# Kernel optimization log

Measured on AMD Instinct MI355X. Metric: run time of the kernel, lower is better.

## Reference

```python
"""One post-norm (DeepNorm) hybrid decoder layer: a macaron pair of half-step SwiGLU FFNs
surrounding a Griffin-style gated merge of three parallel token mixers.

Branches, all reading the same post-normalised residual stream and fed by one combined
input projection:
  A. multi-head latent attention (low-rank compressed q and kv, decoupled shared rotary key)
  B. forgetting attention (FoX): causal softmax with a data-dependent cumulative log-forget bias
  C. cross-attention into BATCH x 256 memory tokens

Inputs:  x (BATCH, SEQ, D_MODEL) f32, mem (BATCH, 256, D_MODEL) f32, positions (BATCH, SEQ) int32,
         per-layer parameters stacked along a leading DEPTH axis.
Output:  (BATCH, SEQ, D_MODEL)
"""
import jax, jax.numpy as jnp
from jax import lax
import numpy as np

D_MODEL = 1024
BATCH = 4
SEQ = 8192
DEPTH = 1

MEM_LEN = 256
MLA_HEADS = 8
MLA_NOPE_DIM = 64
MLA_ROPE_DIM = 32
MLA_V_DIM = 64
MLA_Q_LORA = 384
MLA_KV_LORA = 256
FOX_HEADS = 8
FOX_HEAD_DIM = 64
MEM_HEADS = 4
MEM_HEAD_DIM = 128
N_BRANCHES = 3
D_FF = 2816
BLOCK_Q = 128
ROPE_THETA = 10000.0
LN_EPS = 1e-5
RMS_EPS = 1e-6
DEEPNORM_ALPHA = (2.0 * DEPTH) ** 0.25
DEEPNORM_BETA = (8.0 * DEPTH) ** -0.25
MLA_W = MLA_HEADS * MLA_V_DIM
FOX_W = FOX_HEADS * FOX_HEAD_DIM
MEM_W = MEM_HEADS * MEM_HEAD_DIM
IN_COLS = MLA_Q_LORA + MLA_KV_LORA + MLA_ROPE_DIM + 3 * FOX_W + FOX_HEADS + MEM_W + N_BRANCHES * D_MODEL


def layer_norm(x, g, b):
    xf = x.astype(jnp.float32)
    mu = jnp.mean(xf, axis=-1, keepdims=True)
    var = jnp.mean(jnp.square(xf - mu), axis=-1, keepdims=True)
    y = (xf - mu) * lax.rsqrt(var + LN_EPS)
    return (y * g.astype(jnp.float32) + b.astype(jnp.float32)).astype(x.dtype)


def rms_norm(x, g):
    xf = x.astype(jnp.float32)
    y = xf * lax.rsqrt(jnp.mean(jnp.square(xf), axis=-1, keepdims=True) + RMS_EPS)
    return (y * g.astype(jnp.float32)).astype(x.dtype)


def apply_rope(x, positions):
    half = x.shape[-1] // 2
    inv_freq = ROPE_THETA ** (-jnp.arange(half, dtype=jnp.float32) / half)
    ang = positions.astype(jnp.float32)[..., None] * inv_freq
    cos = jnp.cos(ang)[:, :, None, :].astype(x.dtype)
    sin = jnp.sin(ang)[:, :, None, :].astype(x.dtype)
    x1, x2 = x[..., :half], x[..., half:]
    return jnp.concatenate([x1 * cos - x2 * sin, x2 * cos + x1 * sin], axis=-1)


def swiglu_ffn(x, w_in, w_down):
    a, b = jnp.split(x @ w_in, 2, axis=-1)
    return (jax.nn.silu(a) * b) @ w_down


def causal_block_attention(q, k, v, scale, fcum=None):
    """Causal softmax attention swept over BLOCK_Q-query blocks.
    q, k: (B, H, S, Dk); v: (B, H, S, Dv); fcum: optional (B, H, S) float32 cumulative
    log forget gates F, adding F[t] - F[s] = sum_{s<j<=t} log f_j to logit[t, s]."""
    b, h, s, dk = q.shape
    dv = v.shape[-1]
    nb = s // BLOCK_Q
    q_blocks = q.reshape(b, h, nb, BLOCK_Q, dk).transpose(2, 0, 1, 3, 4)
    key_pos = jnp.arange(s)
    xs = (jnp.arange(nb), q_blocks)
    if fcum is not None:
        xs = xs + (fcum.reshape(b, h, nb, BLOCK_Q).transpose(2, 0, 1, 3),)

    def attend_block(blk):
        i, q_i = blk[0], blk[1]
        logits = jnp.einsum('bhqd,bhkd->bhqk', q_i, k, preferred_element_type=jnp.float32) * scale
        if fcum is not None:
            logits = logits + (blk[2][..., :, None] - fcum[..., None, :])
        q_pos = i * BLOCK_Q + jnp.arange(BLOCK_Q)
        causal = key_pos[None, :] <= q_pos[:, None]
        logits = jnp.where(causal, logits, -jnp.inf)
        p = jax.nn.softmax(logits, axis=-1)
        return jnp.einsum('bhqk,bhkd->bhqd', p.astype(v.dtype), v)

    out = lax.map(attend_block, xs)
    return out.transpose(1, 2, 0, 3, 4).reshape(b, h, s, dv)


def hybrid_mixer(h, mem, positions, w_in, b_gate, mla_q_norm, mla_w_uq, mla_kv_norm, mla_w_ukv,
                 fox_b_f, mem_w_kv, w_br_mla, w_br_fox, w_br_mem, w_out):
    B, S, _ = h.shape
    sizes = (MLA_Q_LORA, MLA_KV_LORA, MLA_ROPE_DIM, FOX_W, FOX_W, FOX_W, FOX_HEADS, MEM_W)
    splits = np.cumsum(sizes).tolist()
    proj = h @ w_in
    c_q, c_kv, k_pe, fq, fk, fv, f_logit, mq, gates = jnp.split(proj, splits, axis=-1)

    q = (rms_norm(c_q, mla_q_norm) @ mla_w_uq).reshape(B, S, MLA_HEADS, MLA_NOPE_DIM + MLA_ROPE_DIM)
    q = jnp.concatenate([q[..., :MLA_NOPE_DIM], apply_rope(q[..., MLA_NOPE_DIM:], positions)], axis=-1)
    kv = (rms_norm(c_kv, mla_kv_norm) @ mla_w_ukv).reshape(B, S, MLA_HEADS, MLA_NOPE_DIM + MLA_V_DIM)
    k_nope, v_mla = kv[..., :MLA_NOPE_DIM], kv[..., MLA_NOPE_DIM:]
    k_rope = apply_rope(k_pe[:, :, None, :], positions)
    k = jnp.concatenate([k_nope, jnp.broadcast_to(k_rope, (B, S, MLA_HEADS, MLA_ROPE_DIM))], axis=-1)
    o_mla = causal_block_attention(q.transpose(0, 2, 1, 3), k.transpose(0, 2, 1, 3),
                                   v_mla.transpose(0, 2, 1, 3),
                                   (MLA_NOPE_DIM + MLA_ROPE_DIM) ** -0.5)
    o_mla = o_mla.transpose(0, 2, 1, 3).reshape(B, S, MLA_W)

    log_f = jax.nn.log_sigmoid((f_logit + fox_b_f).astype(jnp.float32))
    fcum = jnp.cumsum(log_f, axis=1).transpose(0, 2, 1)
    to_heads = lambda t: t.reshape(B, S, FOX_HEADS, FOX_HEAD_DIM).transpose(0, 2, 1, 3)
    o_fox = causal_block_attention(to_heads(fq), to_heads(fk), to_heads(fv),
                                   FOX_HEAD_DIM ** -0.5, fcum)
    o_fox = o_fox.transpose(0, 2, 1, 3).reshape(B, S, FOX_W)

    mk, mv = jnp.split(mem @ mem_w_kv, 2, axis=-1)
    mk = mk.reshape(B, MEM_LEN, MEM_HEADS, MEM_HEAD_DIM)
    mv = mv.reshape(B, MEM_LEN, MEM_HEADS, MEM_HEAD_DIM)
    mqh = mq.reshape(B, S, MEM_HEADS, MEM_HEAD_DIM)
    m_logits = jnp.einsum('bshd,bmhd->bhsm', mqh, mk, preferred_element_type=jnp.float32) * MEM_HEAD_DIM ** -0.5
    m_p = jax.nn.softmax(m_logits, axis=-1).astype(mv.dtype)
    o_mem = jnp.einsum('bhsm,bmhd->bshd', m_p, mv).reshape(B, S, MEM_W)

    g = jax.nn.sigmoid(gates + b_gate).reshape(B, S, N_BRANCHES, D_MODEL)
    merged = (g[:, :, 0] * (o_mla @ w_br_mla)
              + g[:, :, 1] * (o_fox @ w_br_fox)
              + g[:, :, 2] * (o_mem @ w_br_mem))
    return merged @ w_out


def setup_inputs(seed: int = 0) -> dict:
    key = jax.random.key(seed)
    ks = jax.random.split(key, 32)
    L = DEPTH

    def nrm(k, shape, scale):
        return jax.random.normal(k, shape, jnp.float32) * scale

    x = nrm(ks[0], (BATCH, SEQ, D_MODEL), 1.0)
    mem = nrm(ks[1], (BATCH, MEM_LEN, D_MODEL), 1.0)
    start = jax.random.randint(ks[2], (BATCH, 1), 0, 1024, dtype=jnp.int32)
    positions = (start + jnp.arange(SEQ, dtype=jnp.int32)[None, :]).astype(jnp.int32)
    return {
        "x": x,
        "mem": mem,
        "positions": positions,
        "ln1_g": 1.0 + nrm(ks[3], (L, D_MODEL), 0.02),
        "ln1_b": nrm(ks[4], (L, D_MODEL), 0.02),
        "ffn1_w_in": nrm(ks[5], (L, D_MODEL, 2 * D_FF), D_MODEL ** -0.5),
        "ffn1_w_down": nrm(ks[6], (L, D_FF, D_MODEL), D_FF ** -0.5 * DEEPNORM_BETA),
        "w_in": nrm(ks[7], (L, D_MODEL, IN_COLS), D_MODEL ** -0.5),
        "b_gate": nrm(ks[8], (L, N_BRANCHES * D_MODEL), 0.01),
        "mla_q_norm": 1.0 + nrm(ks[9], (L, MLA_Q_LORA), 0.02),
        "mla_w_uq": nrm(ks[10], (L, MLA_Q_LORA, MLA_HEADS * (MLA_NOPE_DIM + MLA_ROPE_DIM)), MLA_Q_LORA ** -0.5),
        "mla_kv_norm": 1.0 + nrm(ks[11], (L, MLA_KV_LORA), 0.02),
        "mla_w_ukv": nrm(ks[12], (L, MLA_KV_LORA, MLA_HEADS * (MLA_NOPE_DIM + MLA_V_DIM)), MLA_KV_LORA ** -0.5),
        "fox_b_f": 2.0 + nrm(ks[13], (L, FOX_HEADS), 0.5),
        "mem_w_kv": nrm(ks[14], (L, D_MODEL, 2 * MEM_W), D_MODEL ** -0.5),
        "w_br_mla": nrm(ks[15], (L, MLA_W, D_MODEL), MLA_W ** -0.5),
        "w_br_fox": nrm(ks[16], (L, FOX_W, D_MODEL), FOX_W ** -0.5),
        "w_br_mem": nrm(ks[17], (L, MEM_W, D_MODEL), MEM_W ** -0.5),
        "w_out": nrm(ks[18], (L, D_MODEL, D_MODEL), D_MODEL ** -0.5 * DEEPNORM_BETA),
        "ln2_g": 1.0 + nrm(ks[19], (L, D_MODEL), 0.02),
        "ln2_b": nrm(ks[20], (L, D_MODEL), 0.02),
        "ffn2_w_in": nrm(ks[21], (L, D_MODEL, 2 * D_FF), D_MODEL ** -0.5),
        "ffn2_w_down": nrm(ks[22], (L, D_FF, D_MODEL), D_FF ** -0.5 * DEEPNORM_BETA),
        "ln3_g": 1.0 + nrm(ks[23], (L, D_MODEL), 0.02),
        "ln3_b": nrm(ks[24], (L, D_MODEL), 0.02),
    }


def reference(x, mem, positions, ln1_g, ln1_b, ffn1_w_in, ffn1_w_down, w_in, b_gate,
              mla_q_norm, mla_w_uq, mla_kv_norm, mla_w_ukv, fox_b_f, mem_w_kv,
              w_br_mla, w_br_fox, w_br_mem, w_out, ln2_g, ln2_b,
              ffn2_w_in, ffn2_w_down, ln3_g, ln3_b):
    for l in range(DEPTH):
        x = layer_norm(DEEPNORM_ALPHA * x + 0.5 * swiglu_ffn(x, ffn1_w_in[l], ffn1_w_down[l]),
                       ln1_g[l], ln1_b[l])
        mix = hybrid_mixer(x, mem, positions, w_in[l], b_gate[l], mla_q_norm[l], mla_w_uq[l],
                           mla_kv_norm[l], mla_w_ukv[l], fox_b_f[l], mem_w_kv[l],
                           w_br_mla[l], w_br_fox[l], w_br_mem[l], w_out[l])
        x = layer_norm(DEEPNORM_ALPHA * x + mix, ln2_g[l], ln2_b[l])
        x = layer_norm(DEEPNORM_ALPHA * x + 0.5 * swiglu_ffn(x, ffn2_w_in[l], ffn2_w_down[l]),
                       ln3_g[l], ln3_b[l])
    return x
```

## Files before the change

### kernel.hip

```cpp
#include <hip/hip_runtime.h>
#include <hip/hip_cooperative_groups.h>
#include <cstdio>
#include <cstdint>
#include <cmath>
namespace cg = cooperative_groups;
namespace pg8 {
#define PG8_LAS __attribute__((address_space(3)))
typedef unsigned short bf16_t;
typedef short bf16x8 __attribute__((ext_vector_type(8)));
typedef float f32x4 __attribute__((ext_vector_type(4)));
typedef unsigned u32x4 __attribute__((ext_vector_type(4)));
constexpr int BM = 256, BK = 64, HALF = 128, HTB = HALF * BK * 2  , STAGE_BYTES = 8 * HTB, NXCD = 8, WGM = 8;

__host__ __device__ __forceinline__ int lds_byte(int r, int c) { const int st = (r >> 4) * 2 + (c >> 5), rr = r & 15, cc = c & 31, ob = rr * 64 + cc * 2; return st * 1024 + (ob ^ (((ob >> 9) & 1) << 5)); }
__host__ __device__ __forceinline__ void stage_rc(int b, int& R, int& C) { const int st = b / 1024, sb = b % 1024, swz = sb ^ (((sb >> 9) & 1) << 5); R = (st >> 1) * 16 + swz / 64; C = (st & 1) * 32 + (swz % 64) / 2; }
__host__ __device__ __forceinline__ int perm32(int rho) { const int n = rho >> 4, i = rho & 15; return 8 * (i >> 2) + 4 * n + (i & 3); }

struct Unit { int pm, pn, am, bn, seg; };
struct Gemm { const bf16_t* A; const bf16_t* Bt; int M, N, K; };

struct StaticOrder {
    int nM, nN, nwg, G, c;
    __host__ __device__ void init(int M, int N, int G_, int c_) { nM = M / BM; nN = N / BM; nwg = nM * nN; G = G_; c = c_; }
    __host__ __device__ bool next(int i, Unit& u) const {
        const long L = (long)i * G + c; if (L >= nwg) return false;
        int wgid = (int)L; { const int q = nwg / NXCD, r = nwg % NXCD, xcd = wgid % NXCD, off = wgid / NXCD; wgid = (xcd < r ? xcd * (q + 1) : r * (q + 1) + (xcd - r) * q) + off; }
        const int nig = WGM * nN, gid = wgid / nig, fm = gid * WGM, gsz = (nM - fm) < WGM ? (nM - fm) : WGM;
        u.pm = fm + ((wgid % nig) % gsz); u.pn = (wgid % nig) / gsz; u.am = u.pm; u.bn = u.pn; u.seg = 0; return true;
    }
};

__device__ __forceinline__ unsigned cvt_pk_bf16(float lo, float hi) { unsigned r; asm volatile("v_cvt_pk_bf16_f32 %0, %1, %2" : "=v"(r) : "v"(lo), "v"(hi)); return r; }
typedef float f32x2 __attribute__((ext_vector_type(2)));
template <class Epi, class Sched, bool ALIGN_EPI = false, bool SP2 = true>
__device__ __forceinline__ void gemm_phase(PG8_LAS unsigned char* lds, const Gemm g, const Sched& S, const Epi& E) {
    int tid_ = threadIdx.x; asm volatile("" : "+v"(tid_));
    const int tid = tid_, wid = __builtin_amdgcn_readfirstlane(tid >> 6), lane = tid & 63, wr = wid >> 2, wc = wid & 3, fr = lane & 15, fq = lane >> 4;
    const int K = g.K, nt = K / BK;
    unsigned voffA[2], voffB[2];
#pragma unroll
    for (int i = 0; i < 2; ++i) { int R, C; stage_rc(tid * 16 + i * 8192, R, C); const int Rb = Epi::PERM ? ((R & ~31) + perm32(R & 31)) : R;
        voffA[i] = (unsigned)(R * K + C) * 2u; voffB[i] = (unsigned)(Rb * K + C) * 2u; }
    const size_t kstep = (size_t)(BK * 2);
    const size_t hstep = (size_t)HALF * K * 2;
    const size_t tstep = 2 * hstep;
    const unsigned ldsw = (unsigned)wid * 1024u;
    const int aoff = lds_byte(wr * 64 + fr, fq * 8), boff = lds_byte(wc * 32 + fr, fq * 8);
#define PG8_SA(b, h) (((b) * 2 + (h)) * HTB)
#define PG8_SB(b, h) ((4 + (b) * 2 + (h)) * HTB)
#define PG8_STAGE(bufoff, gbase, voff) do { _Pragma("unroll") for (int _i = 0; _i < 2; ++_i) \
        __builtin_amdgcn_global_load_lds((const unsigned*)((const char*)(gbase) + (voff)[_i]), (PG8_LAS unsigned*)(lds + (bufoff) + ldsw + _i * 8192), 16, 0, 0); } while (0)
#define PG8_LDA(dst, b, h) do { _Pragma("unroll") for (int m = 0; m < 4; ++m) _Pragma("unroll") for (int k = 0; k < 2; ++k) dst[m][k] = *(const PG8_LAS bf16x8*)(lds + PG8_SA(b, h) + aoff + m * 2048 + k * 1024); } while (0)
#define PG8_LDB(dst, b, h) do { _Pragma("unroll") for (int n = 0; n < 2; ++n) _Pragma("unroll") for (int k = 0; k < 2; ++k) dst[n][k] = *(const PG8_LAS bf16x8*)(lds + PG8_SB(b, h) + boff + n * 2048 + k * 1024); } while (0)
#define PG8_MMA(ai, bj, At, Bt) do { __builtin_amdgcn_s_setprio(1); _Pragma("unroll") for (int m = 0; m < 4; ++m) _Pragma("unroll") for (int n = 0; n < 2; ++n) _Pragma("unroll") for (int k = 0; k < 2; ++k) \
        acc[ai][bj][m][n] = __builtin_amdgcn_mfma_f32_16x16x32_bf16(Bt[n][k], At[m][k], acc[ai][bj][m][n], 0, 0, 0); __builtin_amdgcn_s_setprio(0); } while (0)
#define PG8_WAIT_V(n) asm volatile("s_waitcnt vmcnt(" #n ")" ::: "memory")
#define PG8_WAIT_L(n) asm volatile("s_waitcnt lgkmcnt(" #n ")" ::: "memory")
#define PG8_BAR __builtin_amdgcn_s_barrier()
#define PG8_SCHED __builtin_amdgcn_sched_barrier(0)
    Unit cur, nxt; int ui = 0;
    if (!S.next(0, cur)) return;
    f32x4 acc[2][2][4][2];
#pragma unroll
    for (int a = 0; a < 2; ++a)
#pragma unroll
        for (int b = 0; b < 2; ++b)
#pragma unroll
            for (int m = 0; m < 4; ++m)
#pragma unroll
                for (int n = 0; n < 2; ++n) acc[a][b][m][n] = (f32x4){0.f, 0.f, 0.f, 0.f};
    bf16x8 At[4][2], B0[2][2], B1[2][2];
    const char* cA = (const char*)g.A + (size_t)cur.am * tstep; const char* cB = (const char*)g.Bt + (size_t)cur.bn * tstep;
    if constexpr (SP2) {
        PG8_STAGE(PG8_SB(0, 0), cB, voffB); PG8_STAGE(PG8_SB(0, 1), cB + hstep, voffB); PG8_STAGE(PG8_SA(0, 0), cA, voffA); PG8_STAGE(PG8_SA(0, 1), cA + hstep, voffA);
        if (wr == 1) PG8_BAR;
        PG8_WAIT_V(2); PG8_BAR;
        PG8_STAGE(PG8_SB(1, 0), cB + kstep, voffB); PG8_STAGE(PG8_SA(1, 0), cA + kstep, voffA); PG8_STAGE(PG8_SB(1, 1), cB + hstep + kstep, voffB);
        PG8_WAIT_V(6); PG8_BAR;
    } else {
        PG8_STAGE(PG8_SB(0, 0), cB, voffB); PG8_STAGE(PG8_SA(0, 0), cA, voffA); PG8_STAGE(PG8_SB(0, 1), cB + hstep, voffB); PG8_STAGE(PG8_SA(0, 1), cA + hstep, voffA);
        if (wr == 1) PG8_BAR;
        PG8_WAIT_V(4); PG8_BAR;
        PG8_STAGE(PG8_SB(1, 0), cB + kstep, voffB); PG8_STAGE(PG8_SA(1, 0), cA + kstep, voffA); PG8_STAGE(PG8_SB(1, 1), cB + hstep + kstep, voffB);
        PG8_WAIT_V(6); PG8_BAR;
    }
    for (;;) {
        const bool has_next = S.next(ui + 1, nxt);
        const char* nA = has_next ? (const char*)g.A + (size_t)nxt.am * tstep : cA; const char* nB = has_next ? (const char*)g.Bt + (size_t)nxt.bn * tstep : cB;
#pragma nounroll
        for (int t = 0; t < nt; t += 2) {
            const bool last = (t == nt - 2);
            const char* a1 = cA + (size_t)(t + 1) * kstep;
            const char* a2 = last ? nA : cA + (size_t)(t + 2) * kstep; const char* b2 = last ? nB : cB + (size_t)(t + 2) * kstep;
            const char* a3 = a2 + kstep; const char* b3 = b2 + kstep;
            if constexpr (SP2) {
            PG8_LDB(B0, 0, 0); PG8_LDB(B1, 0, 1); PG8_SCHED; PG8_LDA(At, 0, 0); PG8_STAGE(PG8_SA(1, 1), a1 + hstep, voffA);
            PG8_WAIT_V(8); PG8_WAIT_L(0); PG8_BAR; PG8_MMA(0, 0, At, B0); PG8_MMA(0, 1, At, B1); PG8_BAR; PG8_SCHED;
            PG8_LDA(At, 0, 1); PG8_STAGE(PG8_SB(0, 0), b2, voffB); PG8_STAGE(PG8_SB(0, 1), b2 + hstep, voffB); PG8_STAGE(PG8_SA(0, 0), a2, voffA);
            PG8_WAIT_V(8); PG8_WAIT_L(0); PG8_BAR; PG8_MMA(1, 0, At, B0); PG8_MMA(1, 1, At, B1); PG8_BAR; PG8_SCHED;
            PG8_LDB(B0, 1, 0); PG8_LDB(B1, 1, 1); PG8_SCHED; PG8_LDA(At, 1, 0); PG8_STAGE(PG8_SA(0, 1), a2 + hstep, voffA);
            PG8_WAIT_V(8); PG8_WAIT_L(0); PG8_BAR; PG8_MMA(0, 0, At, B0); PG8_MMA(0, 1, At, B1); PG8_BAR; PG8_SCHED;
            PG8_LDA(At, 1, 1); PG8_STAGE(PG8_SB(1, 0), b3, voffB); PG8_STAGE(PG8_SB(1, 1), b3 + hstep, voffB); PG8_STAGE(PG8_SA(1, 0), a3, voffA);
            PG8_WAIT_V(8); PG8_WAIT_L(0); PG8_BAR; PG8_MMA(1, 0, At, B0); PG8_MMA(1, 1, At, B1); PG8_BAR; PG8_SCHED;
            } else {
            PG8_LDB(B0, 0, 0); PG8_SCHED; PG8_LDA(At, 0, 0); PG8_STAGE(PG8_SA(1, 1), a1 + hstep, voffA);
            PG8_WAIT_L(8); PG8_BAR; PG8_WAIT_L(0); PG8_MMA(0, 0, At, B0); PG8_BAR; PG8_SCHED;
            PG8_LDB(B1, 0, 1); PG8_STAGE(PG8_SB(0, 0), b2, voffB);
            PG8_BAR; PG8_WAIT_L(0); PG8_MMA(0, 1, At, B1); PG8_BAR;
            PG8_LDA(At, 0, 1); PG8_STAGE(PG8_SA(0, 0), a2, voffA);
            PG8_BAR; PG8_WAIT_L(0); PG8_MMA(1, 0, At, B0); PG8_BAR; PG8_SCHED;
            PG8_STAGE(PG8_SB(0, 1), b2 + hstep, voffB);
            PG8_WAIT_V(6); PG8_BAR; PG8_MMA(1, 1, At, B1); PG8_BAR;
            PG8_LDB(B0, 1, 0); PG8_SCHED; PG8_LDA(At, 1, 0); PG8_STAGE(PG8_SA(0, 1), a2 + hstep, voffA);
            PG8_WAIT_L(8); PG8_BAR; PG8_WAIT_L(0); PG8_MMA(0, 0, At, B0); PG8_BAR; PG8_SCHED;
            PG8_LDB(B1, 1, 1); PG8_STAGE(PG8_SB(1, 0), b3, voffB);
            PG8_BAR; PG8_WAIT_L(0); PG8_MMA(0, 1, At, B1); PG8_BAR;
            PG8_LDA(At, 1, 1); PG8_STAGE(PG8_SA(1, 0), a3, voffA);
            PG8_BAR; PG8_WAIT_L(0); PG8_MMA(1, 0, At, B0); PG8_BAR; PG8_SCHED;
            PG8_STAGE(PG8_SB(1, 1), b3 + hstep, voffB);
            PG8_WAIT_V(6); PG8_BAR; PG8_MMA(1, 1, At, B1); PG8_BAR;
            }
        }
        if constexpr (ALIGN_EPI) { if (wr == 0) PG8_BAR; }
        E(acc, cur, wr, wc, fr, fq);
        if (!has_next) break;
        if (!Epi::keep(cur)) {
#pragma unroll
        for (int a = 0; a < 2; ++a)
#pragma unroll
            for (int b = 0; b < 2; ++b)
#pragma unroll
                for (int m = 0; m < 4; ++m)
#pragma unroll
                    for (int n = 0; n < 2; ++n) acc[a][b][m][n] = (f32x4){0.f, 0.f, 0.f, 0.f};
        }
        cur = nxt; cA = nA; cB = nB; ++ui;
        if constexpr (ALIGN_EPI) { if (wr == 1) PG8_BAR; }
    }
    PG8_WAIT_V(0);
    if constexpr (!ALIGN_EPI) { if (wr == 0) PG8_BAR; }
    PG8_BAR;
#undef PG8_SA
#undef PG8_SB
#undef PG8_STAGE
#undef PG8_LDA
#undef PG8_LDB
#undef PG8_MMA
#undef PG8_WAIT_V
#undef PG8_WAIT_L
#undef PG8_BAR
#undef PG8_SCHED
}

struct SegOrder {
    StaticOrder b; int a1, a2, bN;
    __device__ void init(int M, int N, int G_, int c_, int a1_, int a2_) { b.init(M, N, G_, c_); a1 = a1_; a2 = a2_; bN = N / BM; }
    __device__ bool next(int i, Unit& u) const { if (!b.next(i / 3, u)) return false; const int s = i % 3; u.seg = s; u.am = u.pm + (s == 0 ? 0 : (s == 1 ? a1 : a2)); u.bn = u.pn + s * bN; return true; }
};

constexpr float LOG2E = 1.4426950408889634f;
__device__ __forceinline__ float sigm(float x) { return __builtin_amdgcn_rcpf(1.f + __expf(-x)); }
__device__ __forceinline__ u32x4 pack8(const f32x4 v0, const f32x4 v1) { u32x4 w; w.x = cvt_pk_bf16(v0[0], v0[1]); w.y = cvt_pk_bf16(v0[2], v0[3]); w.z = cvt_pk_bf16(v1[0], v1[1]); w.w = cvt_pk_bf16(v1[2], v1[3]); return w; }
__device__ __forceinline__ void unpack8(const u32x4 w, f32x4& v0, f32x4& v1) {
    v0[0] = __uint_as_float(w.x << 16); v0[1] = __uint_as_float(w.x & 0xffff0000u); v0[2] = __uint_as_float(w.y << 16); v0[3] = __uint_as_float(w.y & 0xffff0000u);
    v1[0] = __uint_as_float(w.z << 16); v1[1] = __uint_as_float(w.z & 0xffff0000u); v1[2] = __uint_as_float(w.w << 16); v1[3] = __uint_as_float(w.w & 0xffff0000u); }

struct EpiPlain {
    static constexpr bool PERM = true; static __device__ __forceinline__ bool keep(const Unit&) { return false; }
    bf16_t* O; int ldc; float sc;
    __device__ __forceinline__ void operator()(f32x4 (&acc)[2][2][4][2], const Unit& u, int wr, int wc, int fr, int fq) const {
        const int row0 = u.pm * BM + wr * 64 + fr, col0 = u.pn * BM + wc * 32 + 8 * fq;
#pragma unroll
        for (int ai = 0; ai < 2; ++ai)
#pragma unroll
            for (int m = 0; m < 4; ++m) { bf16_t* rowp = O + (size_t)(row0 + ai * HALF + m * 16) * ldc + col0;
#pragma unroll
                for (int bj = 0; bj < 2; ++bj) *(u32x4*)(rowp + bj * HALF) = pack8(acc[ai][bj][m][0] * sc, acc[ai][bj][m][1] * sc); }
    }
};
struct EpiSwiglu {
    static constexpr bool PERM = true; static __device__ __forceinline__ bool keep(const Unit&) { return false; }
    bf16_t* H; int ldh;
    __device__ __forceinline__ void operator()(f32x4 (&acc)[2][2][4][2], const Unit& u, int wr, int wc, int fr, int fq) const {
        const int row0 = u.pm * BM + wr * 64 + fr, col0 = u.pn * HALF + wc * 32 + 8 * fq;
#pragma unroll
        for (int ai = 0; ai < 2; ++ai)
#pragma unroll
            for (int m = 0; m < 4; ++m) {
                f32x4 v0, v1;
#pragma unroll
                for (int i = 0; i < 4; ++i) { const float a0 = acc[ai][0][m][0][i], a1 = acc[ai][0][m][1][i];
                    v0[i] = a0 * sigm(a0) * acc[ai][1][m][0][i]; v1[i] = a1 * sigm(a1) * acc[ai][1][m][1][i]; }
                *(u32x4*)(H + (size_t)(row0 + ai * HALF + m * 16) * ldh + col0) = pack8(v0, v1); }
    }
};
struct EpiRes {
    static constexpr bool PERM = false; static __device__ __forceinline__ bool keep(const Unit&) { return false; }
    const float* res; float* out; float alpha, beta;
    __device__ __forceinline__ void operator()(f32x4 (&acc)[2][2][4][2], const Unit& u, int wr, int wc, int fr, int fq) const {
        const int row0 = u.pm * BM + wr * 64 + fr, col0 = u.pn * BM + wc * 32 + 4 * fq;
#pragma unroll
        for (int ai = 0; ai < 2; ++ai)
#pragma unroll
            for (int m = 0; m < 4; ++m) { const size_t off = (size_t)(row0 + ai * HALF + m * 16) * 1024 + col0;
#pragma unroll
                for (int bj = 0; bj < 2; ++bj)
#pragma unroll
                    for (int n = 0; n < 2; ++n) { const f32x4 r = *(const f32x4*)(res + off + bj * HALF + n * 16); *(f32x4*)(out + off + bj * HALF + n * 16) = r * alpha + acc[ai][bj][m][n] * beta; } }
    }
};
struct EpiProj {
    static constexpr bool PERM = true; static __device__ __forceinline__ bool keep(const Unit&) { return false; }
    bf16_t *G, *FQ, *FK, *FV, *MQ, *CQ, *CKV; float* SIDE; const float* bgate;
    __device__ __forceinline__ void operator()(f32x4 (&acc)[2][2][4][2], const Unit& u, int wr, int wc, int fr, int fq) const {
        const int row0 = u.pm * BM + wr * 64 + fr, pn = u.pn;
#pragma unroll
        for (int bj = 0; bj < 2; ++bj) {
            const int col = pn * BM + bj * HALF + wc * 32 + 8 * fq;
            bf16_t* base; int ld, dcol; float sc = 1.f; bool gate = false;
            if (pn < 12) { base = G; ld = 3072; dcol = col; gate = true; }
            else if (pn < 14) { base = FQ; ld = 512; dcol = col - 3072; sc = 0.125f * LOG2E; }
            else if (pn < 16) { base = FK; ld = 512; dcol = col - 3584; }
            else if (pn < 18) { base = FV; ld = 512; dcol = col - 4096; }
            else if (pn < 20) { base = MQ; ld = 512; dcol = col - 4608; sc = 0.08838834764831845f * LOG2E; }
            else { const int bc = col - 5120;
                if (bc < 384) { base = CQ; ld = 384; dcol = bc; } else if (bc < 640) { base = CKV; ld = 256; dcol = bc - 384; } else { base = nullptr; ld = 0; dcol = bc; } }
            f32x4 b0 = (f32x4){0.f, 0.f, 0.f, 0.f}, b1 = b0;
            if (gate) { b0 = *(const f32x4*)(bgate + col); b1 = *(const f32x4*)(bgate + col + 4); }
            const bool side = (pn == 22) && (bj == 1) && (wc == 0 || (wc == 1 && fq == 0));
#pragma unroll
            for (int ai = 0; ai < 2; ++ai)
#pragma unroll
                for (int m = 0; m < 4; ++m) { const size_t row = (size_t)(row0 + ai * HALF + m * 16);
                    f32x4 v0 = acc[ai][bj][m][0], v1 = acc[ai][bj][m][1];
                    if (gate) {
#pragma unroll
                        for (int i = 0; i < 4; ++i) { v0[i] = sigm(v0[i] + b0[i]); v1[i] = sigm(v1[i] + b1[i]); } }
                    else { v0 = v0 * sc; v1 = v1 * sc; }
                    if (base) *(u32x4*)(base + row * ld + dcol) = pack8(v0, v1);
                    if (side) { float* sp = SIDE + row * 40 + (dcol - 640); *(f32x4*)sp = v0; *(f32x4*)(sp + 4) = v1; } }
        }
    }
};
struct EpiKvup {
    static constexpr bool PERM = true; static __device__ __forceinline__ bool keep(const Unit&) { return false; }
    bf16_t* KN; bf16_t* VM;
    __device__ __forceinline__ void operator()(f32x4 (&acc)[2][2][4][2], const Unit& u, int wr, int wc, int fr, int fq) const {
        const int row0 = u.pm * BM + wr * 64 + fr; bf16_t* base = ((wc < 2) ? KN : VM) + (2 * u.pn) * 64 + (wc & 1) * 32 + 8 * fq;
#pragma unroll
        for (int ai = 0; ai < 2; ++ai)
#pragma unroll
            for (int m = 0; m < 4; ++m) { bf16_t* rowp = base + (size_t)(row0 + ai * HALF + m * 16) * 512;
#pragma unroll
                for (int bj = 0; bj < 2; ++bj) *(u32x4*)(rowp + bj * 64) = pack8(acc[ai][bj][m][0], acc[ai][bj][m][1]); }
    }
};
struct EpiBranch {
    static constexpr bool PERM = true; static __device__ __forceinline__ bool keep(const Unit& u) { return u.seg < 2; }
    const bf16_t* G; bf16_t* MG;
    __device__ __forceinline__ void operator()(f32x4 (&acc)[2][2][4][2], const Unit& u, int wr, int wc, int fr, int fq) const {
        const int row0 = u.pm * BM + wr * 64 + fr, col0 = u.pn * BM + wc * 32 + 8 * fq, seg = u.seg;
#pragma unroll
        for (int ai = 0; ai < 2; ++ai)
#pragma unroll
            for (int m = 0; m < 4; ++m) { const size_t row = (size_t)(row0 + ai * HALF + m * 16);
#pragma unroll
                for (int bj = 0; bj < 2; ++bj) { const int col = col0 + bj * HALF;
                    f32x4 ga0, ga1; unpack8(*(const u32x4*)(G + row * 3072 + seg * 1024 + col), ga0, ga1);
                    if (seg < 2) { f32x4 gb0, gb1; unpack8(*(const u32x4*)(G + row * 3072 + (seg + 1) * 1024 + col), gb0, gb1);
#pragma unroll
                        for (int i = 0; i < 4; ++i) { acc[ai][bj][m][0][i] *= fmaxf(ga0[i], 1e-30f) * __builtin_amdgcn_rcpf(fmaxf(gb0[i], 1e-30f)); acc[ai][bj][m][1][i] *= fmaxf(ga1[i], 1e-30f) * __builtin_amdgcn_rcpf(fmaxf(gb1[i], 1e-30f)); } }
                    else { f32x4 v0, v1;
#pragma unroll
                        for (int i = 0; i < 4; ++i) { v0[i] = acc[ai][bj][m][0][i] * fmaxf(ga0[i], 1e-30f); v1[i] = acc[ai][bj][m][1][i] * fmaxf(ga1[i], 1e-30f); }
                        *(u32x4*)(MG + row * 1024 + col) = pack8(v0, v1); } } }
    }
};
}

namespace att {
using pg8::bf16_t;
typedef short bf16x8 __attribute__((ext_vector_type(8)));
typedef short s16x4 __attribute__((ext_vector_type(4)));
typedef float f32x16 __attribute__((ext_vector_type(16)));
typedef unsigned u32x4 __attribute__((ext_vector_type(4)));
typedef unsigned u32x2 __attribute__((ext_vector_type(2)));
typedef float f32x4 __attribute__((ext_vector_type(4)));
#define ATT_LAS __attribute__((address_space(3)))
struct Args {
    const bf16_t* Q; int qp;
    const bf16_t* KA; int kap;
    const bf16_t* KB; int kbp;
    const bf16_t* V; int vp;
    bf16_t* O; int op;
    const float* RC; const float* RSN;
    const float* F2; float kmax;
};
__device__ __forceinline__ unsigned cvtpk(float lo, float hi) { unsigned r; asm volatile("v_cvt_pk_bf16_f32 %0, %1, %2" : "=v"(r) : "v"(lo), "v"(hi)); return r; }
__device__ __forceinline__ s16x4 vtr(const ATT_LAS unsigned char* p) { return __builtin_bit_cast(s16x4, __builtin_amdgcn_ds_read_tr16_b64_v4i16((ATT_LAS s16x4*)p)); }

template <int DKC, int DVB, bool CAUSAL, bool ROPE, int RG, bool PRUNE>
__device__ __forceinline__ void attn_unit(const Args a, long qrow0, long krow0, int q0, int NT, ATT_LAS unsigned char* lds) {
    int tid_ = threadIdx.x; asm volatile("" : "+v"(tid_));
    const int tid = tid_, lane = tid & 63, r32 = lane & 31, hi = lane >> 5;
    const int wid = __builtin_amdgcn_readfirstlane(tid >> 6);
    constexpr int KSLOT = DKC * 2048, VSLOT = DVB * 4096, NKC = PRUNE ? 8 : 2 * DKC, KL = (NKC + 7) / 8, VL = (DVB * 4 + 7) / 8;
    ATT_LAS unsigned char* Kb = lds; ATT_LAS unsigned char* Vb = lds + 2 * KSLOT;
    const int wrow = wid * 32 * RG;
    bf16x8 qr[RG][DKC];
#pragma unroll
    for (int g = 0; g < RG; ++g) {
        const bf16_t* qrow = a.Q + (size_t)(qrow0 + wrow + g * 32 + r32) * a.qp + hi * 8;
#pragma unroll
        for (int c = 0; c < (PRUNE ? 4 : DKC); ++c) qr[g][c] = *(const bf16x8*)(qrow + c * 16);
        if constexpr (PRUNE) {
            const float f2 = a.F2[q0 + wrow + g * 32 + r32];
            const unsigned h1 = cvtpk(f2, 0.f) & 0xffffu; const float r1 = f2 - __uint_as_float(h1 << 16);
            const unsigned h2 = cvtpk(r1, 0.f) & 0xffffu; const float r2 = r1 - __uint_as_float(h2 << 16); const unsigned h3 = cvtpk(r2, 0.f) & 0xffffu;
            u32x4 w = (u32x4){0x3f803f80u, 0x3f80u | (h1 << 16), h2 | (h3 << 16), 0u};
            if (hi) w = (u32x4){0u, 0u, 0u, 0u};
            qr[g][4] = __builtin_bit_cast(bf16x8, w);
        }
        if constexpr (ROPE) {
            const size_t trow = (size_t)(qrow0 + wrow + g * 32 + r32) * 16 + 8 * hi;
            const f32x4 c0 = *(const f32x4*)(a.RC + trow), c1 = *(const f32x4*)(a.RC + trow + 4), s0 = *(const f32x4*)(a.RSN + trow), s1 = *(const f32x4*)(a.RSN + trow + 4);
            bf16x8 x1 = qr[g][4], x2 = qr[g][5];
#pragma unroll
            for (int j = 0; j < 8; ++j) { const float cc = j < 4 ? c0[j & 3] : c1[j & 3], ss = j < 4 ? s0[j & 3] : s1[j & 3];
                const float a1 = __uint_as_float((unsigned)(unsigned short)x1[j] << 16), a2 = __uint_as_float((unsigned)(unsigned short)x2[j] << 16);
                const float r1 = a1 * cc - a2 * ss, r2 = a2 * cc + a1 * ss;
                x1[j] = (short)(cvtpk(r1, 0.f) & 0xffffu); x2[j] = (short)(cvtpk(r2, 0.f) & 0xffffu); }
            qr[g][4] = x1; qr[g][5] = x2;
        }
    }
#define ATT_DMA(t, buf) do { const size_t kr_ = (size_t)(krow0 + 64 * (t)); \
    _Pragma("unroll") for (int j = 0; j < KL; ++j) { const int c8 = wid + 8 * j; if (c8 < NKC) { \
        const bf16_t* src = (c8 < 8) ? (a.KA + (kr_ + lane) * a.kap + c8 * 8) : (a.KB + (kr_ + lane) * a.kbp + (c8 - 8) * 8); \
        __builtin_amdgcn_global_load_lds((const unsigned*)src, (ATT_LAS unsigned*)(Kb + (buf) * KSLOT + c8 * 1024), 16, 0, 0); } } \
    _Pragma("unroll") for (int j = 0; j < VL; ++j) { const int pc = wid + 8 * j; if (pc < DVB * 4) { \
        __builtin_amdgcn_global_load_lds((const unsigned*)(a.V + (kr_ + 16 * (pc & 3) + (lane >> 2)) * a.vp + 32 * (pc >> 2) + (lane & 3) * 8), (ATT_LAS unsigned*)(Vb + (buf) * VSLOT + pc * 1024), 16, 0, 0); } } } while (0)
    float ub[RG]; bool gdone[RG]; bool wdone = false;
    ATT_LAS unsigned* cnt = (ATT_LAS unsigned*)(lds + 2 * KSLOT + 2 * VSLOT);
    if constexpr (PRUNE) {
#pragma unroll
        for (int g = 0; g < RG; ++g) { float nq = 0.f;
#pragma unroll
            for (int c = 0; c < 4; ++c)
#pragma unroll
                for (int j = 0; j < 8; ++j) { const float v = __uint_as_float((unsigned)(unsigned short)qr[g][c][j] << 16); nq += v * v; }
            nq += __shfl_xor(nq, 32);
            ub[g] = sqrtf(nq) * a.kmax + 2.f + a.F2[q0 + wrow + g * 32 + r32]; gdone[g] = false; }
        if (tid == 0) cnt[0] = 0u;
    }
    float fst = 0.f;
#define ATT_KBIAS(buf) do { const unsigned h1 = cvtpk(fst, 0.f) & 0xffffu; const float r1 = fst - __uint_as_float(h1 << 16); \
        const unsigned h2 = cvtpk(r1, 0.f) & 0xffffu; const float r2 = r1 - __uint_as_float(h2 << 16); const unsigned h3 = cvtpk(r2, 0.f) & 0xffffu; \
        *(ATT_LAS u32x4*)(Kb + (buf) * KSLOT + 8 * 1024 + lane * 16) = (u32x4){(h1 ^ 0x8000u) | ((h2 ^ 0x8000u) << 16), (h3 ^ 0x8000u) | 0x3f800000u, 0x3f803f80u, 0u}; } while (0)
    if constexpr (PRUNE) {
        if (wid == 0) { fst = a.F2[64 * (NT - 1) + lane]; ATT_KBIAS(0); }
        if (wid == 1) { *(ATT_LAS u32x4*)(Kb + 9 * 1024 + lane * 16) = (u32x4){0u, 0u, 0u, 0u}; *(ATT_LAS u32x4*)(Kb + KSLOT + 9 * 1024 + lane * 16) = (u32x4){0u, 0u, 0u, 0u}; }
    }
    ATT_DMA(PRUNE ? NT - 1 : 0, 0);
    asm volatile("s_waitcnt vmcnt(0)" ::: "memory");
    __syncthreads();
    f32x16 o[RG][DVB];
    float mrun[RG], lrun[RG];
#pragma unroll
    for (int g = 0; g < RG; ++g) { mrun[g] = -1e30f; lrun[g] = 0.f;
#pragma unroll
        for (int d = 0; d < DVB; ++d)
#pragma unroll
            for (int r = 0; r < 16; ++r) o[g][d][r] = 0.f; }
    const int koff = hi * 1024 + r32 * 16;
    const int voff = ((lane >> 4) & 1) * 32 + (lane & 3) * 8 + (4 * hi + ((lane & 15) >> 2)) * 64;
    const int qw0 = q0 + wrow;
    for (int it = 0; it < NT; ++it) {
        const int t = PRUNE ? NT - 1 - it : it, buf = it & 1;
        if constexpr (PRUNE) { if (tid == 0) cnt[(it + 1) % 3] = 0u; }
        float f2e = 0.f; if constexpr (PRUNE) { if (t > 0) f2e = a.F2[64 * t - 1]; }
        if (it + 1 < NT) { ATT_DMA(PRUNE ? t - 1 : t + 1, buf ^ 1); if constexpr (PRUNE) { if (wid == 0) fst = a.F2[64 * (t - 1) + lane]; } }
        const bool active = (!CAUSAL || (64 * t <= qw0 + 32 * RG - 1)) && !(PRUNE && wdone);
        if (active) {
            f32x16 s0[RG], s1[RG];
#pragma unroll
            for (int g = 0; g < RG; ++g)
#pragma unroll
                for (int r = 0; r < 16; ++r) { s0[g][r] = 0.f; s1[g][r] = 0.f; }
            const ATT_LAS unsigned char* kp = Kb + buf * KSLOT + koff;
#pragma unroll
            for (int c = 0; c < DKC; ++c) {
                const bf16x8 k0 = *(const ATT_LAS bf16x8*)(kp + c * 2048), k1 = *(const ATT_LAS bf16x8*)(kp + c * 2048 + 512);
#pragma unroll
                for (int g = 0; g < RG; ++g) {
                    s0[g] = __builtin_amdgcn_mfma_f32_32x32x16_bf16(k0, qr[g][c], s0[g], 0, 0, 0);
                    s1[g] = __builtin_amdgcn_mfma_f32_32x32x16_bf16(k1, qr[g][c], s1[g], 0, 0, 0);
                }
            }
            u32x4 pw[RG][4];
#pragma unroll
            for (int g = 0; g < RG; ++g) {
                if (CAUSAL && (64 * t + 63 > qw0 + 32 * g)) {
                    const int kb = 64 * t + 4 * hi, qpos = qw0 + 32 * g + r32;
#pragma unroll
                    for (int r = 0; r < 16; ++r) { const int kv = kb + (r & 3) + 8 * (r >> 2); if (kv > qpos) s0[g][r] = -INFINITY; if (kv + 32 > qpos) s1[g][r] = -INFINITY; }
                }
                float rm = __builtin_fmaxf(s0[g][0], s1[g][0]), rm2 = __builtin_fmaxf(s0[g][1], s1[g][1]);
#pragma unroll
                for (int r = 2; r < 16; r += 2) { rm = __builtin_fmaxf(__builtin_fmaxf(rm, s0[g][r]), s1[g][r]); rm2 = __builtin_fmaxf(__builtin_fmaxf(rm2, s0[g][r + 1]), s1[g][r + 1]); }
                rm = __builtin_fmaxf(rm, rm2);
                { const auto rr = __builtin_amdgcn_permlane32_swap(__float_as_uint(rm), __float_as_uint(rm), false, false); rm = __builtin_fmaxf(__uint_as_float(rr[0]), __uint_as_float(rr[1])); }
                const float mn = __builtin_fmaxf(mrun[g], rm);
                if (__builtin_amdgcn_ballot_w64(mn > mrun[g]) != 0ull) {
                    const float alpha = __builtin_amdgcn_exp2f(mrun[g] - mn);
                    lrun[g] *= alpha;
#pragma unroll
                    for (int d = 0; d < DVB; ++d)
#pragma unroll
                        for (int r = 0; r < 16; ++r) o[g][d][r] *= alpha;
                    mrun[g] = mn;
                }
                float sm[4] = {0.f, 0.f, 0.f, 0.f};
#pragma unroll
                for (int r = 0; r < 16; ++r) { s0[g][r] = __builtin_amdgcn_exp2f(s0[g][r] - mn); s1[g][r] = __builtin_amdgcn_exp2f(s1[g][r] - mn); sm[r & 1] += s0[g][r]; sm[2 + (r & 1)] += s1[g][r]; }
                lrun[g] += (sm[0] + sm[1]) + (sm[2] + sm[3]);
                if constexpr (PRUNE) { if (t > 0) {
                    if (__builtin_amdgcn_ballot_w64((ub[g] - f2e - mrun[g]) < -40.f) == ~0ull) gdone[g] = true; } }
#pragma unroll
                for (int i = 0; i < 4; ++i) { pw[g][0][i] = cvtpk(s0[g][2 * i], s0[g][2 * i + 1]); pw[g][1][i] = cvtpk(s0[g][8 + 2 * i], s0[g][9 + 2 * i]);
                    pw[g][2][i] = cvtpk(s1[g][2 * i], s1[g][2 * i + 1]); pw[g][3][i] = cvtpk(s1[g][8 + 2 * i], s1[g][9 + 2 * i]); }
            }
            const ATT_LAS unsigned char* vpp = Vb + buf * VSLOT + voff;
#pragma unroll
            for (int d = 0; d < DVB; ++d)
#pragma unroll
                for (int ks = 0; ks < 4; ++ks) {
                    const s16x4 lo = vtr(vpp + d * 4096 + ks * 1024), hh = vtr(vpp + d * 4096 + ks * 1024 + 512);
                    const bf16x8 vf = (bf16x8){lo[0], lo[1], lo[2], lo[3], hh[0], hh[1], hh[2], hh[3]};
#pragma unroll
                    for (int g = 0; g < RG; ++g) o[g][d] = __builtin_amdgcn_mfma_f32_32x32x16_bf16(vf, __builtin_bit_cast(bf16x8, pw[g][ks]), o[g][d], 0, 0, 0);
                }
        }
        if constexpr (PRUNE) { if (wid == 0 && it + 1 < NT) ATT_KBIAS(buf ^ 1);
            bool all = true;
#pragma unroll
            for (int g = 0; g < RG; ++g) all = all && gdone[g];
            wdone = wdone || all;
            if (wdone && lane == 0) __hip_atomic_fetch_add(cnt + (it % 3), 1u, __ATOMIC_RELAXED, __HIP_MEMORY_SCOPE_WORKGROUP); }
        asm volatile("s_waitcnt vmcnt(0) lgkmcnt(0)" ::: "memory");
        __syncthreads();
        if constexpr (PRUNE) { if (((volatile ATT_LAS unsigned*)cnt)[it % 3] == 8u) break; }
    }
    if constexpr (PRUNE) __syncthreads();
#pragma unroll
    for (int g = 0; g < RG; ++g) {
        const float lt = lrun[g] + __shfl_xor(lrun[g], 32);
        const float inv = 1.f / lt;
        bf16_t* orow = a.O + (size_t)(qrow0 + wrow + g * 32 + r32) * a.op + 4 * hi;
#pragma unroll
        for (int d = 0; d < DVB; ++d)
#pragma unroll
            for (int gg = 0; gg < 4; ++gg) { u32x2 w; w.x = cvtpk(o[g][d][4 * gg] * inv, o[g][d][4 * gg + 1] * inv); w.y = cvtpk(o[g][d][4 * gg + 2] * inv, o[g][d][4 * gg + 3] * inv);
                *(u32x2*)(orow + 32 * d + 8 * gg) = w; }
    }
#undef ATT_DMA
#undef ATT_KBIAS
}
}

using pg8::bf16_t; using pg8::f32x4; using pg8::u32x4;
#define LAS __attribute__((address_space(3)))
constexpr int NB = 4, S = 8192, T = NB * S, D = 1024, FF = 2816, NPROJ = 5888, NWAVES = 8;
constexpr float ALPHA = 1.189207115002721f;
constexpr size_t MiB = 1u << 20;
constexpr size_t WS_RS = 2 * MiB;
constexpr size_t WS_RC = 3 * MiB;
constexpr size_t WS_RSN = 5 * MiB;
constexpr size_t WS_SIDE = 7 * MiB;
constexpr size_t WS_MEMB = 12 * MiB;
constexpr size_t WS_MEMKV = 14 * MiB;
constexpr size_t WS_WIN = 16 * MiB;
constexpr size_t WS_WUQ = 28 * MiB;
constexpr size_t WS_WUKV = 29 * MiB;
constexpr size_t WS_WMKV = 30 * MiB;
constexpr size_t WS_KR = 32 * MiB;
constexpr size_t WS_XB = 34 * MiB;
constexpr size_t WS_QM = 34 * MiB;
constexpr size_t WS_WBR = 82 * MiB;
constexpr size_t WS_WOUT = 87 * MiB;
constexpr size_t WS_H = 98 * MiB;
constexpr size_t WS_G = 98 * MiB;
constexpr size_t WS_SLOT0 = 290 * MiB;
constexpr size_t WS_FQ = 338 * MiB;
constexpr size_t WS_MQ = 434 * MiB;
constexpr size_t WS_FK = 370 * MiB;
constexpr size_t WS_FV = 402 * MiB;
constexpr size_t WS_KN = 370 * MiB;
constexpr size_t WS_VM = 402 * MiB;
constexpr size_t WS_MG = 370 * MiB;
constexpr size_t WS_WA = 480 * MiB;
constexpr size_t WS_WD = 491 * MiB;
constexpr size_t WS_END = 512 * MiB;
constexpr size_t ATILE = (size_t)256 * 512 * 2;
static_assert(WS_MQ + (size_t)T * 512 * 2 <= WS_WA && WS_WD + (size_t)1024 * 2816 * 2 <= WS_END && (WS_FQ - WS_SLOT0) % ATILE == 0 && (WS_MQ - WS_SLOT0) % ATILE == 0 && WS_MG + (size_t)T * 1024 * 2 <= WS_MQ, "ws map");
constexpr int LDS_BYTES = 147456;

__device__ __forceinline__ unsigned f2bf(float f) { unsigned u = __builtin_bit_cast(unsigned, f); return (u + 0x7fffu + ((u >> 16) & 1u)) >> 16; }
__device__ __forceinline__ unsigned pk2(float lo, float hi) { return f2bf(lo) | (f2bf(hi) << 16); }
__device__ __forceinline__ float bf2f(unsigned b) { return __uint_as_float(b << 16); }
__device__ __forceinline__ float wave_sum(float v) {
#pragma unroll
    for (int o = 1; o < 64; o <<= 1) v += __shfl_xor(v, o);
    return v;
}
#define LDS_WAIT() asm volatile("s_waitcnt lgkmcnt(0)" ::: "memory")

__device__ __forceinline__ int map_ffn(int c) { return c < FF ? ((c >> 7) << 8) + (c & 127) : (((c - FF) >> 7) << 8) + 128 + ((c - FF) & 127); }
__device__ __forceinline__ int map_win(int c) {
    if (c < 384) return 5120 + c;
    if (c < 640) return 5504 + (c - 384);
    if (c < 672) return 5760 + (c - 640);
    if (c < 1184) return 3072 + (c - 672);
    if (c < 1696) return 3584 + (c - 1184);
    if (c < 2208) return 4096 + (c - 1696);
    if (c < 2216) return 5792 + (c - 2208);
    if (c < 2728) return 4608 + (c - 2216);
    return c - 2728;
}
template <int MODE>
__device__ __forceinline__ void tr_mat(const float* __restrict__ W, int K, int N, const float* __restrict__ ks, bf16_t* WT, int ldt, int kmul, LAS float* scr, int gw, int NGW, int lane) {
    const int nblk = (N + 31) / 32, items = (K / 64) * nblk;
    for (int it = gw; it < items; it += NGW) {
        const int kb = it / nblk, nb = it % nblk, k0 = 64 * kb, n0 = 32 * nb;
        const int r8 = lane >> 3, c4 = (lane & 7) * 4; const bool ok = n0 + c4 < N;
        f32x4 v[8];
#pragma unroll
        for (int i = 0; i < 8; ++i) v[i] = ok ? __builtin_nontemporal_load((const f32x4*)(W + (size_t)(k0 + 8 * i + r8) * N + n0 + c4)) : (f32x4){0.f, 0.f, 0.f, 0.f};
#pragma unroll
        for (int i = 0; i < 8; ++i) { const int kk = 8 * i + r8; if (ks) v[i] = v[i] * ks[k0 + kk];
            scr[kk * 33 + c4] = v[i][0]; scr[kk * 33 + c4 + 1] = v[i][1]; scr[kk * 33 + c4 + 2] = v[i][2]; scr[kk * 33 + c4 + 3] = v[i][3]; }
        LDS_WAIT(); asm volatile("" ::: "memory");
        const int c = lane & 7, dc = kb * kmul + 8 * c;
#pragma unroll
        for (int j = 0; j < 4; ++j) { const int n = (lane >> 3) + 8 * j, sc = n0 + n;
            if (sc < N) { const LAS float* s = scr + (8 * c) * 33 + n;
                u32x4 o; o.x = pk2(s[0 * 33], s[1 * 33]); o.y = pk2(s[2 * 33], s[3 * 33]); o.z = pk2(s[4 * 33], s[5 * 33]); o.w = pk2(s[6 * 33], s[7 * 33]);
                const int dr = MODE == 1 ? map_ffn(sc) : (MODE == 2 ? map_win(sc) : sc);
                *(u32x4*)(WT + (size_t)dr * ldt + dc) = o; } }
        LDS_WAIT(); asm volatile("" ::: "memory");
    }
}
__device__ __forceinline__ void cvt_copy(const float* __restrict__ src, bf16_t* dst, size_t n, size_t gt, size_t NTH) {
    size_t i = gt * 8;
    for (; i + 3 * NTH * 8 < n; i += 4 * NTH * 8) {
        f32x4 a[4], b[4];
#pragma unroll
        for (int u = 0; u < 4; ++u) { a[u] = __builtin_nontemporal_load((const f32x4*)(src + i + u * NTH * 8)); b[u] = __builtin_nontemporal_load((const f32x4*)(src + i + u * NTH * 8 + 4)); }
#pragma unroll
        for (int u = 0; u < 4; ++u) { u32x4 o; o.x = pk2(a[u][0], a[u][1]); o.y = pk2(a[u][2], a[u][3]); o.z = pk2(b[u][0], b[u][1]); o.w = pk2(b[u][2], b[u][3]); *(u32x4*)(dst + i + u * NTH * 8) = o; }
    }
    for (; i < n; i += NTH * 8) { const f32x4 a = *(const f32x4*)(src + i), b = *(const f32x4*)(src + i + 4);
        u32x4 o; o.x = pk2(a[0], a[1]); o.y = pk2(a[2], a[3]); o.z = pk2(b[0], b[1]); o.w = pk2(b[2], b[3]); *(u32x4*)(dst + i) = o; }
}
__device__ __forceinline__ void ln_row(const float* xrow, const float* __restrict__ g, const float* __restrict__ b, float* outf, bf16_t* outb, int lane) {
    f32x4 v[4]; float s = 0.f;
#pragma unroll
    for (int j = 0; j < 4; ++j) { v[j] = *(const f32x4*)(xrow + 4 * lane + 256 * j); s += (v[j][0] + v[j][1]) + (v[j][2] + v[j][3]); }
    const float mean = wave_sum(s) * (1.f / D); float s2 = 0.f;
#pragma unroll
    for (int j = 0; j < 4; ++j) { v[j] = v[j] - mean; s2 += (v[j][0] * v[j][0] + v[j][1] * v[j][1]) + (v[j][2] * v[j][2] + v[j][3] * v[j][3]); }
    const float rstd = 1.f / sqrtf(wave_sum(s2) * (1.f / D) + 1e-5f);
#pragma unroll
    for (int j = 0; j < 4; ++j) { const f32x4 gg = *(const f32x4*)(g + 4 * lane + 256 * j), bb = *(const f32x4*)(b + 4 * lane + 256 * j);
        const f32x4 y = v[j] * rstd * gg + bb;
        if (outf) *(f32x4*)(outf + 4 * lane + 256 * j) = y;
        if (outb) { unsigned long long w = (unsigned long long)pk2(y[0], y[1]) | ((unsigned long long)pk2(y[2], y[3]) << 32); *(unsigned long long*)(outb + 4 * lane + 256 * j) = w; } }
}

#define XB_TMO      128
#define XB_XCNT(j)  (256  + 64 * (j))
#define XB_XSUB(j)  (1280 + 64 * (j))
#define XB_XGEN(j)  (2304 + 64 * (j))
#define XB_TOP      3328
#define XB_TOPGEN   3392
#define XCD_BAR_WORDS 3456
#define XB_SPIN_CAP (1u << 18)

__device__ __forceinline__ unsigned xb_ld(unsigned* p)              { return __hip_atomic_load(p, __ATOMIC_RELAXED, __HIP_MEMORY_SCOPE_AGENT); }
__device__ __forceinline__ unsigned xb_add(unsigned* p, unsigned v) { return __hip_atomic_fetch_add(p, v, __ATOMIC_RELAXED, __HIP_MEMORY_SCOPE_AGENT); }
__device__ __forceinline__ unsigned xb_xcc_id() { return (unsigned)__builtin_amdgcn_s_getreg((3 << 11) | 20) & 0xFu; }
#define XB_SPIN(cond, bar) do { unsigned _sp = 0; while (cond) { __builtin_amdgcn_s_sleep(1); \
    if ((++_sp & 255u) == 0u) { if (xb_ld(&(bar)[XB_TMO])) break; if (_sp > XB_SPIN_CAP) { atomicAdd(&(bar)[XB_TMO], 1u); break; } } } } while (0)

struct XcdBarrier {
    unsigned* bar; unsigned x;
    volatile LAS unsigned* st;
};

__device__ __forceinline__ XcdBarrier xcd_barrier_post(unsigned* bar, volatile LAS unsigned* st) {
    XcdBarrier b; b.bar = bar; b.x = xb_xcc_id(); b.st = st;
    if (threadIdx.x == 0) (void)xb_add(&bar[XB_XCNT(b.x)], 1u);
    return b;
}
__device__ __forceinline__ void xcd_barrier_complete(unsigned* bar, unsigned x, unsigned& nloc, unsigned& nx) {
    const unsigned G = gridDim.x * gridDim.y * gridDim.z;
    unsigned sum, cnt, mine, sp = 0u;
    for (;;) {
        sum = 0u; cnt = 0u; mine = 0u;
#pragma unroll
        for (unsigned j = 0; j < 16; ++j) { const unsigned c = xb_ld(&bar[XB_XCNT(j)]); sum += c; cnt += (c > 0u) ? 1u : 0u; mine = (j == x) ? c : mine; }
        if (sum == G) break;
        __builtin_amdgcn_s_sleep(1);
        if ((++sp & 255u) == 0u) { if (xb_ld(&bar[XB_TMO])) break; if (sp > XB_SPIN_CAP) { atomicAdd(&bar[XB_TMO], 1u); break; } }
    }
    nloc = mine > 0u ? mine : 1u; nx = cnt > 0u ? cnt : 1u;
}

__device__ __forceinline__ void xcd_barrier(const XcdBarrier& b) {
    asm volatile("s_waitcnt vmcnt(0)" ::: "memory");
    __syncthreads();
    if (threadIdx.x == 0) {
        unsigned* bar = b.bar;
        __builtin_amdgcn_s_waitcnt(0);
        unsigned nloc = b.st[0], nx = b.st[1];
        if (nloc == 0u) { xcd_barrier_complete(bar, b.x, nloc, nx); b.st[0] = nloc; b.st[1] = nx; }
        const unsigned old = xb_add(&bar[XB_XSUB(b.x)], 1u);
        const unsigned gen = old / nloc;
        if (old + 1u == (gen + 1u) * nloc) {
            __builtin_amdgcn_fence(__ATOMIC_RELEASE, "agent");
            asm volatile("s_waitcnt vmcnt(0)" ::: "memory");
            const unsigned og = xb_add(&bar[XB_TOP], 1u);
            const unsigned tg = og / nx;
            if (og + 1u == (tg + 1u) * nx) xb_add(&bar[XB_TOPGEN], 1u);
            else XB_SPIN(xb_ld(&bar[XB_TOPGEN]) == tg, bar);
            __builtin_amdgcn_fence(__ATOMIC_ACQUIRE, "agent");
            xb_add(&bar[XB_XGEN(b.x)], 1u);
            asm volatile("s_waitcnt vmcnt(0)" ::: "memory");
        } else {
            XB_SPIN(xb_ld(&bar[XB_XGEN(b.x)]) == gen, bar);
            __builtin_amdgcn_fence(__ATOMIC_ACQUIRE, "agent");
            asm volatile("s_waitcnt vmcnt(0)" ::: "memory");
        }
    }
    __syncthreads();
}

__device__ __forceinline__ void ln_rows2(float* R, int m0, int m1, const float* __restrict__ g, const float* __restrict__ b, bf16_t* XBo, bool wf, int lane) {
    f32x4 v[2][4]; float s[2] = {0.f, 0.f};
#pragma unroll
    for (int r = 0; r < 2; ++r) { const float* xrow = R + (size_t)(r ? m1 : m0) * D;
#pragma unroll
        for (int j = 0; j < 4; ++j) { v[r][j] = *(const f32x4*)(xrow + 4 * lane + 256 * j); s[r] += (v[r][j][0] + v[r][j][1]) + (v[r][j][2] + v[r][j][3]); } }
    float mean[2], rstd[2];
#pragma unroll
    for (int r = 0; r < 2; ++r) { mean[r] = wave_sum(s[r]) * (1.f / D); float s2 = 0.f;
#pragma unroll
        for (int j = 0; j < 4; ++j) { v[r][j] = v[r][j] - mean[r]; s2 += (v[r][j][0] * v[r][j][0] + v[r][j][1] * v[r][j][1]) + (v[r][j][2] * v[r][j][2] + v[r][j][3] * v[r][j][3]); }
        rstd[r] = 1.f / sqrtf(wave_sum(s2) * (1.f / D) + 1e-5f); }
#pragma unroll
    for (int j = 0; j < 4; ++j) { const f32x4 gg = *(const f32x4*)(g + 4 * lane + 256 * j), bb = *(const f32x4*)(b + 4 * lane + 256 * j);
#pragma unroll
        for (int r = 0; r < 2; ++r) { const size_t off = (size_t)(r ? m1 : m0) * D + 4 * lane + 256 * j; const f32x4 y = v[r][j] * rstd[r] * gg + bb;
            if (wf) *(f32x4*)(R + off) = y;
            if (XBo) { unsigned long long w = (unsigned long long)pk2(y[0], y[1]) | ((unsigned long long)pk2(y[2], y[3]) << 32); *(unsigned long long*)(XBo + off) = w; } } }
}

#ifndef PH_MASK
#define PH_MASK 0xFFFF
#endif
struct Params { const float* in[25]; float* out; unsigned char* ws; };

__global__ void __launch_bounds__(NWAVES * 64) mega_fwd(Params p) {
    extern __shared__ __attribute__((aligned(16))) unsigned char lds_raw[];
    cg::grid_group grid = cg::this_grid();
    LAS unsigned char* lds = (LAS unsigned char*)lds_raw;
    const int wave = __builtin_amdgcn_readfirstlane((int)threadIdx.x >> 6);
#define PHASE_IDS() int tid_o = threadIdx.x; asm volatile("" : "+v"(tid_o)); const int tid = tid_o, lane = tid & 63; const size_t gt = (size_t)bx * (NWAVES * 64) + tid; (void)lane; (void)gt
    const int G = gridDim.x, bx = blockIdx.x;
    const int gw = bx * NWAVES + wave, NGW = G * NWAVES;
    const size_t NTH = (size_t)G * (NWAVES * 64);
    unsigned char* ws = p.ws;
    const float* x = p.in[0]; const float* mem = p.in[1]; const int* positions = (const int*)p.in[2];
    float* R = p.out;
    float* KMAX = (float*)(ws + WS_RS); float* F2T = (float*)(ws + 1 * MiB); float* RC = (float*)(ws + WS_RC); float* RSN = (float*)(ws + WS_RSN); float* SIDE = (float*)(ws + WS_SIDE);
    bf16_t* MEMB = (bf16_t*)(ws + WS_MEMB); bf16_t* MEMKV = (bf16_t*)(ws + WS_MEMKV);
    bf16_t* WIN = (bf16_t*)(ws + WS_WIN); bf16_t* WUQ = (bf16_t*)(ws + WS_WUQ); bf16_t* WUKV = (bf16_t*)(ws + WS_WUKV); bf16_t* WMKV = (bf16_t*)(ws + WS_WMKV);
    bf16_t* KR = (bf16_t*)(ws + WS_KR); bf16_t* XB = (bf16_t*)(ws + WS_XB); bf16_t* QM = (bf16_t*)(ws + WS_QM); bf16_t* WBR = (bf16_t*)(ws + WS_WBR); bf16_t* WOUT = (bf16_t*)(ws + WS_WOUT);
    bf16_t* HB = (bf16_t*)(ws + WS_H); bf16_t* GB = (bf16_t*)(ws + WS_G); bf16_t* SLOT0 = (bf16_t*)(ws + WS_SLOT0); bf16_t* CQ = SLOT0; bf16_t* CKV = SLOT0 + (size_t)T * 384; bf16_t* FQ = (bf16_t*)(ws + WS_FQ); bf16_t* MQ = (bf16_t*)(ws + WS_MQ);
    bf16_t* FK = (bf16_t*)(ws + WS_FK); bf16_t* FV = (bf16_t*)(ws + WS_FV); bf16_t* KN = (bf16_t*)(ws + WS_KN); bf16_t* VM = (bf16_t*)(ws + WS_VM); bf16_t* MG = (bf16_t*)(ws + WS_MG);
    bf16_t* WA = (bf16_t*)(ws + WS_WA); bf16_t* WD = (bf16_t*)(ws + WS_WD);
    LAS float* scr = (LAS float*)(lds + wave * 16384);
    volatile LAS unsigned* MISC = (volatile LAS unsigned*)(lds + 131072 + 256);
    unsigned* barw = (unsigned*)ws;
    { PHASE_IDS();
      if (tid < 2) MISC[tid] = 0u;
      if (bx == 0) for (int i = tid; i < XCD_BAR_WORDS; i += NWAVES * 64) barw[i] = 0u; }

#if (PH_MASK >> 0) & 1
    { PHASE_IDS();
    tr_mat<1>(p.in[5], D, 2 * FF, nullptr, WA, D, 64, scr, gw, NGW, lane);
    tr_mat<0>(p.in[6], FF, D, nullptr, WD, FF, 64, scr, gw, NGW, lane);
    tr_mat<2>(p.in[7], D, 5800, nullptr, WIN, D, 64, scr, gw, NGW, lane);
    tr_mat<0>(p.in[10], 384, 768, p.in[9], WUQ, 384, 64, scr, gw, NGW, lane);
    tr_mat<0>(p.in[12], 256, 1024, p.in[11], WUKV, 256, 64, scr, gw, NGW, lane);
    tr_mat<0>(p.in[14], D, 1024, nullptr, WMKV, D, 64, scr, gw, NGW, lane);
    for (size_t i = gt * 8; i < (size_t)88 * D; i += NTH * 8) *(u32x4*)(WIN + (size_t)5800 * D + i) = (u32x4){0u, 0u, 0u, 0u};
    if (gt < 32) KMAX[gt] = 0.f;
    cvt_copy(x, XB, (size_t)T * D, gt, NTH);
    cvt_copy(mem, MEMB, (size_t)NB * 256 * D, gt, NTH);
    for (size_t i = gt; i < (size_t)T * 16; i += NTH) {
        const int row = (int)(i >> 4), f = (int)(i & 15);
        const float invf = (float)exp2(-(double)f * (13.287712379549449 / 16.0));
        const float ang = (float)positions[row] * invf;
        const double rev = (double)ang * 0.15915494309189535; const float fr = (float)(rev - __builtin_rint(rev));
        RC[i] = __builtin_amdgcn_cosf(fr); RSN[i] = __builtin_amdgcn_sinf(fr);
    }
    }
#endif
    grid.sync();
    const XcdBarrier xb = xcd_barrier_post(barw, MISC);

#if (PH_MASK >> 1) & 1
    { PHASE_IDS();
    { pg8::Gemm g{XB, WA, T, 2 * FF, D}; pg8::StaticOrder so; so.init(T, 2 * FF, G, bx);
      pg8::EpiSwiglu E{HB, FF}; pg8::gemm_phase<pg8::EpiSwiglu, pg8::StaticOrder, true>(lds, g, so, E); }
    }
#endif
    xcd_barrier(xb);
#if (PH_MASK >> 2) & 1
    { PHASE_IDS();
    { pg8::Gemm g{HB, WD, T, D, FF}; pg8::StaticOrder so; so.init(T, D, G, bx);
      pg8::EpiRes E{x, R, ALPHA, 0.5f}; pg8::gemm_phase<pg8::EpiRes, pg8::StaticOrder, true>(lds, g, so, E); }
    }
#endif
    xcd_barrier(xb);
#if (PH_MASK >> 3) & 1
    { PHASE_IDS();
    for (int m = gw; m < T; m += 2 * NGW) { if (m + NGW < T) ln_rows2(R, m, m + NGW, p.in[3], p.in[4], XB, true, lane); else ln_row(R + (size_t)m * D, p.in[3], p.in[4], R + (size_t)m * D, XB + (size_t)m * D, lane); }
    }
#endif
    xcd_barrier(xb);
#if (PH_MASK >> 4) & 1
    { PHASE_IDS();
    { pg8::Gemm g{XB, WIN, T, NPROJ, D}; pg8::StaticOrder so; so.init(T, NPROJ, G, bx);
      pg8::EpiProj E{GB, FQ, FK, FV, MQ, CQ, CKV, SIDE, p.in[8]}; pg8::gemm_phase<pg8::EpiProj, pg8::StaticOrder, true>(lds, g, so, E); }
    { pg8::Gemm g{MEMB, WMKV, NB * 256, 1024, D}; pg8::StaticOrder so; so.init(NB * 256, 1024, G, (bx + 128) % G);
      pg8::EpiPlain E{MEMKV, 1024, 1.f}; pg8::gemm_phase<pg8::EpiPlain, pg8::StaticOrder, true>(lds, g, so, E); }
    }
#endif
    xcd_barrier(xb);
#if (PH_MASK >> 5) & 1
    { PHASE_IDS();
    if (bx < 32) {
        const int b = bx >> 3, h = bx & 7; LAS double* sh = (LAS double*)lds;
        const float bfh = p.in[13][h]; float lf[16]; double loc = 0.0;
#pragma unroll
        for (int j = 0; j < 16; ++j) { const float xx = SIDE[((size_t)b * S + 16 * tid + j) * 40 + 32 + h] + bfh; lf[j] = fminf(xx, 0.f) - log1pf(__expf(-fabsf(xx))); loc += (double)lf[j]; }
        double incl = loc;
#pragma unroll
        for (int o = 1; o < 64; o <<= 1) { const double v = __shfl_up(incl, o); if (lane >= o) incl += v; }
        if (lane == 63) sh[wave] = incl;
        __syncthreads();
        double run = incl - loc;
        for (int w = 0; w < wave; ++w) run += sh[w];
#pragma unroll
        for (int j = 0; j < 16; ++j) { run += (double)lf[j];
            const float f2 = (float)(run * 1.4426950408889634);
            F2T[(size_t)bx * S + 16 * tid + j] = f2; }
        __syncthreads();
    }
    float kmrun = 0.f; int curb = gw >> 13;
    for (int m0 = gw; m0 < T; m0 += 2 * NGW) {
        u32x4 kraw[2], qraw[2], vraw[2]; float x1[2], x2[2], cc[2], ss[2]; bool has[2];
#pragma unroll
        for (int r = 0; r < 2; ++r) { const int m = m0 + r * NGW; has[r] = m < T; const size_t mm = has[r] ? (size_t)m : (size_t)m0;
            kraw[r] = *(const u32x4*)(FK + mm * 512 + lane * 8);
            qraw[r] = (lane < 48) ? *(const u32x4*)(CQ + mm * 384 + lane * 8) : (u32x4){0u, 0u, 0u, 0u};
            vraw[r] = (lane < 32) ? *(const u32x4*)(CKV + mm * 256 + lane * 8) : (u32x4){0u, 0u, 0u, 0u};
            x1[r] = 0.f; x2[r] = 0.f; cc[r] = 0.f; ss[r] = 0.f;
            if (lane < 16) { x1[r] = SIDE[mm * 40 + lane]; x2[r] = SIDE[mm * 40 + 16 + lane]; cc[r] = RC[mm * 16 + lane]; ss[r] = RSN[mm * 16 + lane]; } }
#pragma unroll
        for (int r = 0; r < 2; ++r) { if (!has[r]) continue;
            const int m = m0 + r * NGW; const int bb = m >> 13;
            if (bb != curb) { if ((lane & 7) == 0) atomicMax((unsigned*)KMAX + curb * 8 + (lane >> 3), __float_as_uint(kmrun)); kmrun = 0.f; curb = bb; }
            f32x4 k0, k1; pg8::unpack8(kraw[r], k0, k1); float ks = 0.f;
#pragma unroll
            for (int i = 0; i < 4; ++i) ks += k0[i] * k0[i] + k1[i] * k1[i];
            ks += __shfl_xor(ks, 1); ks += __shfl_xor(ks, 2); ks += __shfl_xor(ks, 4);
            kmrun = fmaxf(kmrun, ks);
            f32x4 a0, a1, c0, c1; float sq = 0.f, sq2 = 0.f;
            pg8::unpack8(qraw[r], a0, a1); pg8::unpack8(vraw[r], c0, c1);
#pragma unroll
            for (int i = 0; i < 4; ++i) { sq += a0[i] * a0[i] + a1[i] * a1[i]; sq2 += c0[i] * c0[i] + c1[i] * c1[i]; }
            const float rq = 1.f / sqrtf(wave_sum(sq) * (1.f / 384.f) + 1e-6f), rkv = 1.f / sqrtf(wave_sum(sq2) * (1.f / 256.f) + 1e-6f);
            if (lane < 48) *(u32x4*)(CQ + (size_t)m * 384 + lane * 8) = pg8::pack8(a0 * rq, a1 * rq);
            if (lane < 32) *(u32x4*)(CKV + (size_t)m * 256 + lane * 8) = pg8::pack8(c0 * rkv, c1 * rkv);
            if (lane < 16) { KR[(size_t)m * 32 + lane] = (bf16_t)f2bf(x1[r] * cc[r] - x2[r] * ss[r]); KR[(size_t)m * 32 + 16 + lane] = (bf16_t)f2bf(x2[r] * cc[r] + x1[r] * ss[r]); } }
    }
    if ((lane & 7) == 0) atomicMax((unsigned*)KMAX + curb * 8 + (lane >> 3), __float_as_uint(kmrun));
    tr_mat<0>(p.in[15], 512, D, nullptr, WBR, 512, 64, scr, gw, NGW, lane);
    tr_mat<0>(p.in[16], 512, D, nullptr, WBR + (size_t)1024 * 512, 512, 64, scr, gw, NGW, lane);
    tr_mat<0>(p.in[17], 512, D, nullptr, WBR + (size_t)2048 * 512, 512, 64, scr, gw, NGW, lane);
    tr_mat<0>(p.in[18], D, D, nullptr, WOUT, D, 64, scr, gw, NGW, lane);
    __syncthreads();
    for (int u = bx; u < NB * 4 * 32; u += G) {
        const int b = u >> 7, hm = (u >> 5) & 3, qb = u & 31;
        att::Args a{MQ + hm * 128, 512, MEMKV + hm * 128, 1024, MEMKV + hm * 128 + 64, 1024, MEMKV + 512 + hm * 128, 1024, MQ + hm * 128, 512, nullptr, nullptr, nullptr, 0.f};
        att::attn_unit<8, 4, false, false, 1, false>(a, (long)b * S + qb * 256, (long)b * 256, 0, 4, lds);
    }
    }
#endif
    xcd_barrier(xb);
#if (PH_MASK >> 6) & 1
    { PHASE_IDS();
    for (int u = bx; u < 512; u += G) {
        const int v = u & 255, i = u >> 8, vcu = (v & 7) * 32 + (v >> 3), bh = vcu >> 3, s = vcu & 7;
        const int qb = (i == 0) ? s : 15 - s; const int b = bh >> 3, h = bh & 7;
        att::Args a{FQ + h * 64, 512, FK + h * 64, 512, nullptr, 0, FV + h * 64, 512, FQ + h * 64, 512, nullptr, nullptr, F2T + (size_t)bh * S, sqrtf(KMAX[bh]) * 1.001f};
        att::attn_unit<5, 2, true, false, 2, true>(a, (long)b * S + qb * 512, (long)b * S, qb * 512, 8 * (qb + 1), lds);
    }
    }
#endif
    xcd_barrier(xb);
#if (PH_MASK >> 7) & 1
    { PHASE_IDS();
    { pg8::Gemm g{CQ, WUQ, T, 768, 384}; pg8::StaticOrder so; so.init(T, 768, G, bx);
      pg8::EpiPlain E{QM, 768, 0.10206207261596577f * pg8::LOG2E}; pg8::gemm_phase<pg8::EpiPlain, pg8::StaticOrder, true>(lds, g, so, E); }
    { pg8::Gemm g{CKV, WUKV, T, 1024, 256}; pg8::StaticOrder so; so.init(T, 1024, G, bx);
      pg8::EpiKvup E{KN, VM}; pg8::gemm_phase<pg8::EpiKvup, pg8::StaticOrder, true>(lds, g, so, E); }
    }
#endif
    xcd_barrier(xb);
#if (PH_MASK >> 8) & 1
    { PHASE_IDS();
    for (int u = bx; u < 512; u += G) {
        const int v = u & 255, i = u >> 8, vcu = (v & 7) * 32 + (v >> 3), bh = vcu >> 3, s = vcu & 7;
        const int qb = (i == 0) ? s : 15 - s; const int b = bh >> 3, h = bh & 7;
        att::Args a{QM + h * 96, 768, KN + h * 64, 512, KR, 32, VM + h * 64, 512, SLOT0 + h * 64, 512, RC, RSN, nullptr, 0.f};
        att::attn_unit<6, 2, true, true, 2, false>(a, (long)b * S + qb * 512, (long)b * S, qb * 512, 8 * (qb + 1), lds);
    }
    }
#endif
    xcd_barrier(xb);
#if (PH_MASK >> 9) & 1
    { PHASE_IDS();
    { pg8::Gemm g{SLOT0, WBR, T, D, 512}; pg8::SegOrder so; so.init(T, D, G, bx, (int)((WS_FQ - WS_SLOT0) / ATILE), (int)((WS_MQ - WS_SLOT0) / ATILE));
      pg8::EpiBranch E{GB, MG}; pg8::gemm_phase<pg8::EpiBranch, pg8::SegOrder, true>(lds, g, so, E); }
    }
#endif
    xcd_barrier(xb);
#if (PH_MASK >> 10) & 1
    { PHASE_IDS();
    { pg8::Gemm g{MG, WOUT, T, D, D}; pg8::StaticOrder so; so.init(T, D, G, bx);
      pg8::EpiRes E{R, R, ALPHA, 1.f}; pg8::gemm_phase<pg8::EpiRes, pg8::StaticOrder, true>(lds, g, so, E); }
    }
#endif
    xcd_barrier(xb);
#if (PH_MASK >> 11) & 1
    { PHASE_IDS();
    for (int m = gw; m < T; m += 2 * NGW) { if (m + NGW < T) ln_rows2(R, m, m + NGW, p.in[19], p.in[20], XB, true, lane); else ln_row(R + (size_t)m * D, p.in[19], p.in[20], R + (size_t)m * D, XB + (size_t)m * D, lane); }
    tr_mat<1>(p.in[21], D, 2 * FF, nullptr, WA, D, 64, scr, gw, NGW, lane);
    tr_mat<0>(p.in[22], FF, D, nullptr, WD, FF, 64, scr, gw, NGW, lane);
    }
#endif
    xcd_barrier(xb);
#if (PH_MASK >> 12) & 1
    { PHASE_IDS();
    { pg8::Gemm g{XB, WA, T, 2 * FF, D}; pg8::StaticOrder so; so.init(T, 2 * FF, G, bx);
      pg8::EpiSwiglu E{HB, FF}; pg8::gemm_phase<pg8::EpiSwiglu, pg8::StaticOrder, true>(lds, g, so, E); }
    }
#endif
    xcd_barrier(xb);
#if (PH_MASK >> 13) & 1
    { PHASE_IDS();
    { pg8::Gemm g{HB, WD, T, D, FF}; pg8::StaticOrder so; so.init(T, D, G, bx);
      pg8::EpiRes E{R, R, ALPHA, 0.5f}; pg8::gemm_phase<pg8::EpiRes, pg8::StaticOrder, true>(lds, g, so, E); }
    }
#endif
    xcd_barrier(xb);
#if (PH_MASK >> 14) & 1
    { PHASE_IDS();
    for (int m = gw; m < T; m += 2 * NGW) { if (m + NGW < T) ln_rows2(R, m, m + NGW, p.in[23], p.in[24], nullptr, true, lane); else ln_row(R + (size_t)m * D, p.in[23], p.in[24], R + (size_t)m * D, nullptr, lane); }
    }
#endif
}

extern "C" void kernel_launch(void* const* d_in, const int* in_sizes, int n_in, void* d_out, int out_size, void* d_ws, size_t ws_size, hipStream_t stream) {
    static int grid = 0;
    if (grid == 0) {
        if (n_in != 25 || out_size != T * D || ws_size < WS_END) { fprintf(stderr, "kernel_launch: unexpected shapes (n_in %d out %d ws %zu)\n", n_in, out_size, ws_size); grid = -1; return; }
        int dev = 0, cus = 0, per = 0;
        (void)hipGetDevice(&dev); (void)hipDeviceGetAttribute(&cus, hipDeviceAttributeMultiprocessorCount, dev);
        (void)hipFuncSetAttribute((const void*)mega_fwd, hipFuncAttributeMaxDynamicSharedMemorySize, LDS_BYTES);
        (void)hipOccupancyMaxActiveBlocksPerMultiprocessor(&per, (const void*)mega_fwd, NWAVES * 64, LDS_BYTES);
        if (per < 1) per = 1;
        grid = cus * per;
        fprintf(stderr, "kernel_launch: grid %d (cus %d x %d), ws %zu\n", grid, cus, per, ws_size);
    }
    if (grid < 0) return;
    Params p{};
    for (int i = 0; i < 25; ++i) p.in[i] = (const float*)d_in[i];
    p.out = (float*)d_out; p.ws = (unsigned char*)d_ws;
    void* args[] = {&p};
    const hipError_t e = hipLaunchCooperativeKernel((const void*)mega_fwd, dim3(grid), dim3(NWAVES * 64), args, LDS_BYTES, stream);
    if (e != hipSuccess) fprintf(stderr, "kernel_launch: cooperative launch failed: %s (grid %d)\n", hipGetErrorString(e), grid);
}
```

Measured before the change: 2.755 ms.

## Skip online-max rescaling in MLA attention when score bound is provably small

The MLA key-up-projection epilogue now accumulates per-row squared key norms with atomics. Before attention, each block reduces max key norm and max query norm for its head and picks a BOUNDED variant when their product guarantees scores stay below 64. That variant drops the running-max tracking and rescaling and exponentiates raw scores directly. It also switches thread-id and shuffle handling to mbcnt/bpermute helpers and rematerialises workspace pointers from macros, presumably to ease register pressure. The cost is extra atomics, a norm pre-pass, and an overflow-safety check that must hold for the fallback to be correct.

```diff
diff --git a/kernel.hip b/kernel.hip
--- a/kernel.hip
+++ b/kernel.hip
@@ -4,6 +4,10 @@
 #include <cstdint>
 #include <cmath>
 namespace cg = cooperative_groups;
+__device__ __forceinline__ float shx(float v, int o, int lane) { return __int_as_float(__builtin_amdgcn_ds_bpermute((lane ^ o) << 2, __float_as_int(v))); }
+__device__ __forceinline__ double shup_d(double v, int o, int lane) { const int src = (lane - o) << 2; const long long b = __double_as_longlong(v);
+    const int lo = __builtin_amdgcn_ds_bpermute(src, (int)b), hi = __builtin_amdgcn_ds_bpermute(src, (int)(b >> 32)); return __longlong_as_double(((long long)hi << 32) | (unsigned)lo); }
+__device__ __forceinline__ int wg_tid(int wave) { int l; asm volatile("v_mbcnt_lo_u32_b32 %0, -1, 0\n\tv_mbcnt_hi_u32_b32 %0, -1, %0" : "=v"(l)); return wave * 64 + l; }
 namespace pg8 {
 #define PG8_LAS __attribute__((address_space(3)))
 typedef unsigned short bf16_t;
@@ -33,8 +37,8 @@
 __device__ __forceinline__ unsigned cvt_pk_bf16(float lo, float hi) { unsigned r; asm volatile("v_cvt_pk_bf16_f32 %0, %1, %2" : "=v"(r) : "v"(lo), "v"(hi)); return r; }
 typedef float f32x2 __attribute__((ext_vector_type(2)));
 template <class Epi, class Sched, bool ALIGN_EPI = false, bool SP2 = true>
-__device__ __forceinline__ void gemm_phase(PG8_LAS unsigned char* lds, const Gemm g, const Sched& S, const Epi& E) {
-    int tid_ = threadIdx.x; asm volatile("" : "+v"(tid_));
+__device__ __forceinline__ void gemm_phase(PG8_LAS unsigned char* lds, const Gemm g, const Sched& S, const Epi& E, const int wave_in_wg) {
+    int tid_ = wg_tid(wave_in_wg); asm volatile("" : "+v"(tid_));
     const int tid = tid_, wid = __builtin_amdgcn_readfirstlane(tid >> 6), lane = tid & 63, wr = wid >> 2, wc = wid & 3, fr = lane & 15, fq = lane >> 4;
     const int K = g.K, nt = K / BK;
     unsigned voffA[2], voffB[2];
@@ -244,15 +248,20 @@
 };
 struct EpiKvup {
     static constexpr bool PERM = true; static __device__ __forceinline__ bool keep(const Unit&) { return false; }
-    bf16_t* KN; bf16_t* VM;
+    bf16_t* KN; bf16_t* VM; float* NK2;
     __device__ __forceinline__ void operator()(f32x4 (&acc)[2][2][4][2], const Unit& u, int wr, int wc, int fr, int fq) const {
         const int row0 = u.pm * BM + wr * 64 + fr; bf16_t* base = ((wc < 2) ? KN : VM) + (2 * u.pn) * 64 + (wc & 1) * 32 + 8 * fq;
 #pragma unroll
         for (int ai = 0; ai < 2; ++ai)
 #pragma unroll
-            for (int m = 0; m < 4; ++m) { bf16_t* rowp = base + (size_t)(row0 + ai * HALF + m * 16) * 512;
-#pragma unroll
-                for (int bj = 0; bj < 2; ++bj) *(u32x4*)(rowp + bj * 64) = pack8(acc[ai][bj][m][0], acc[ai][bj][m][1]); }
+            for (int m = 0; m < 4; ++m) { const size_t row = (size_t)(row0 + ai * HALF + m * 16); bf16_t* rowp = base + row * 512;
+#pragma unroll
+                for (int bj = 0; bj < 2; ++bj) { const f32x4 v0 = acc[ai][bj][m][0], v1 = acc[ai][bj][m][1];
+                    *(u32x4*)(rowp + bj * 64) = pack8(v0, v1);
+                    if (wc < 2) { float sq = (v0[0] * v0[0] + v0[1] * v0[1]) + (v0[2] * v0[2] + v0[3] * v0[3]) + (v1[0] * v1[0] + v1[1] * v1[1]) + (v1[2] * v1[2] + v1[3] * v1[3]);
+                        sq += shx(sq, 16, fq * 16 + fr); sq += shx(sq, 32, fq * 16 + fr);
+                        if (fq == 0) atomicAdd(NK2 + row * 8 + 2 * u.pn + bj, sq); } }
+                asm volatile("" ::: "memory"); }
     }
 };
 struct EpiBranch {
@@ -299,11 +308,11 @@
 __device__ __forceinline__ unsigned cvtpk(float lo, float hi) { unsigned r; asm volatile("v_cvt_pk_bf16_f32 %0, %1, %2" : "=v"(r) : "v"(lo), "v"(hi)); return r; }
 __device__ __forceinline__ s16x4 vtr(const ATT_LAS unsigned char* p) { return __builtin_bit_cast(s16x4, __builtin_amdgcn_ds_read_tr16_b64_v4i16((ATT_LAS s16x4*)p)); }
 
-template <int DKC, int DVB, bool CAUSAL, bool ROPE, int RG, bool PRUNE>
-__device__ __forceinline__ void attn_unit(const Args a, long qrow0, long krow0, int q0, int NT, ATT_LAS unsigned char* lds) {
-    int tid_ = threadIdx.x; asm volatile("" : "+v"(tid_));
+template <int DKC, int DVB, bool CAUSAL, bool ROPE, int RG, bool PRUNE, bool BOUNDED = false>
+__device__ __forceinline__ void attn_unit(const Args a, long qrow0, long krow0, int q0, int NT, ATT_LAS unsigned char* lds, const int wave_in_wg) {
+    int tid_ = wg_tid(wave_in_wg); asm volatile("" : "+v"(tid_));
     const int tid = tid_, lane = tid & 63, r32 = lane & 31, hi = lane >> 5;
-    const int wid = __builtin_amdgcn_readfirstlane(tid >> 6);
+    const int wid = wave_in_wg;
     constexpr int KSLOT = DKC * 2048, VSLOT = DVB * 4096, NKC = PRUNE ? 8 : 2 * DKC, KL = (NKC + 7) / 8, VL = (DVB * 4 + 7) / 8;
     ATT_LAS unsigned char* Kb = lds; ATT_LAS unsigned char* Vb = lds + 2 * KSLOT;
     const int wrow = wid * 32 * RG;
@@ -348,7 +357,7 @@
             for (int c = 0; c < 4; ++c)
 #pragma unroll
                 for (int j = 0; j < 8; ++j) { const float v = __uint_as_float((unsigned)(unsigned short)qr[g][c][j] << 16); nq += v * v; }
-            nq += __shfl_xor(nq, 32);
+            nq += shx(nq, 32, lane);
             ub[g] = sqrtf(nq) * a.kmax + 2.f + a.F2[q0 + wrow + g * 32 + r32]; gdone[g] = false; }
         if (tid == 0) cnt[0] = 0u;
     }
@@ -404,6 +413,11 @@
 #pragma unroll
                     for (int r = 0; r < 16; ++r) { const int kv = kb + (r & 3) + 8 * (r >> 2); if (kv > qpos) s0[g][r] = -INFINITY; if (kv + 32 > qpos) s1[g][r] = -INFINITY; }
                 }
+                float sm[4] = {0.f, 0.f, 0.f, 0.f};
+                if constexpr (BOUNDED) {
+#pragma unroll
+                    for (int r = 0; r < 16; ++r) { s0[g][r] = __builtin_amdgcn_exp2f(s0[g][r]); s1[g][r] = __builtin_amdgcn_exp2f(s1[g][r]); sm[r & 1] += s0[g][r]; sm[2 + (r & 1)] += s1[g][r]; }
+                } else {
                 float rm = __builtin_fmaxf(s0[g][0], s1[g][0]), rm2 = __builtin_fmaxf(s0[g][1], s1[g][1]);
 #pragma unroll
                 for (int r = 2; r < 16; r += 2) { rm = __builtin_fmaxf(__builtin_fmaxf(rm, s0[g][r]), s1[g][r]); rm2 = __builtin_fmaxf(__builtin_fmaxf(rm2, s0[g][r + 1]), s1[g][r + 1]); }
@@ -419,9 +433,9 @@
                         for (int r = 0; r < 16; ++r) o[g][d][r] *= alpha;
                     mrun[g] = mn;
                 }
-                float sm[4] = {0.f, 0.f, 0.f, 0.f};
 #pragma unroll
                 for (int r = 0; r < 16; ++r) { s0[g][r] = __builtin_amdgcn_exp2f(s0[g][r] - mn); s1[g][r] = __builtin_amdgcn_exp2f(s1[g][r] - mn); sm[r & 1] += s0[g][r]; sm[2 + (r & 1)] += s1[g][r]; }
+                }
                 lrun[g] += (sm[0] + sm[1]) + (sm[2] + sm[3]);
                 if constexpr (PRUNE) { if (t > 0) {
                     if (__builtin_amdgcn_ballot_w64((ub[g] - f2e - mrun[g]) < -40.f) == ~0ull) gdone[g] = true; } }
@@ -453,7 +467,7 @@
     if constexpr (PRUNE) __syncthreads();
 #pragma unroll
     for (int g = 0; g < RG; ++g) {
-        const float lt = lrun[g] + __shfl_xor(lrun[g], 32);
+        const float lt = lrun[g] + shx(lrun[g], 32, lane);
         const float inv = 1.f / lt;
         bf16_t* orow = a.O + (size_t)(qrow0 + wrow + g * 32 + r32) * a.op + 4 * hi;
 #pragma unroll
@@ -507,9 +521,9 @@
 __device__ __forceinline__ unsigned f2bf(float f) { unsigned u = __builtin_bit_cast(unsigned, f); return (u + 0x7fffu + ((u >> 16) & 1u)) >> 16; }
 __device__ __forceinline__ unsigned pk2(float lo, float hi) { return f2bf(lo) | (f2bf(hi) << 16); }
 __device__ __forceinline__ float bf2f(unsigned b) { return __uint_as_float(b << 16); }
-__device__ __forceinline__ float wave_sum(float v) {
-#pragma unroll
-    for (int o = 1; o < 64; o <<= 1) v += __shfl_xor(v, o);
+__device__ __forceinline__ float wave_sum(float v, int lane) {
+#pragma unroll
+    for (int o = 1; o < 64; o <<= 1) v += shx(v, o, lane);
     return v;
 }
 #define LDS_WAIT() asm volatile("s_waitcnt lgkmcnt(0)" ::: "memory")
@@ -565,10 +579,10 @@
     f32x4 v[4]; float s = 0.f;
 #pragma unroll
     for (int j = 0; j < 4; ++j) { v[j] = *(const f32x4*)(xrow + 4 * lane + 256 * j); s += (v[j][0] + v[j][1]) + (v[j][2] + v[j][3]); }
-    const float mean = wave_sum(s) * (1.f / D); float s2 = 0.f;
+    const float mean = wave_sum(s, lane) * (1.f / D); float s2 = 0.f;
 #pragma unroll
     for (int j = 0; j < 4; ++j) { v[j] = v[j] - mean; s2 += (v[j][0] * v[j][0] + v[j][1] * v[j][1]) + (v[j][2] * v[j][2] + v[j][3] * v[j][3]); }
-    const float rstd = 1.f / sqrtf(wave_sum(s2) * (1.f / D) + 1e-5f);
+    const float rstd = 1.f / sqrtf(wave_sum(s2, lane) * (1.f / D) + 1e-5f);
 #pragma unroll
     for (int j = 0; j < 4; ++j) { const f32x4 gg = *(const f32x4*)(g + 4 * lane + 256 * j), bb = *(const f32x4*)(b + 4 * lane + 256 * j);
         const f32x4 y = v[j] * rstd * gg + bb;
@@ -596,9 +610,9 @@
     volatile LAS unsigned* st;
 };
 
-__device__ __forceinline__ XcdBarrier xcd_barrier_post(unsigned* bar, volatile LAS unsigned* st) {
+__device__ __forceinline__ XcdBarrier xcd_barrier_post(unsigned* bar, volatile LAS unsigned* st, int wave_in_wg) {
     XcdBarrier b; b.bar = bar; b.x = xb_xcc_id(); b.st = st;
-    if (threadIdx.x == 0) (void)xb_add(&bar[XB_XCNT(b.x)], 1u);
+    if (wg_tid(wave_in_wg) == 0) (void)xb_add(&bar[XB_XCNT(b.x)], 1u);
     return b;
 }
 __device__ __forceinline__ void xcd_barrier_complete(unsigned* bar, unsigned x, unsigned& nloc, unsigned& nx) {
@@ -615,10 +629,10 @@
     nloc = mine > 0u ? mine : 1u; nx = cnt > 0u ? cnt : 1u;
 }
 
-__device__ __forceinline__ void xcd_barrier(const XcdBarrier& b) {
+__device__ __forceinline__ void xcd_barrier_w(const XcdBarrier& b, int wave_in_wg) {
     asm volatile("s_waitcnt vmcnt(0)" ::: "memory");
     __syncthreads();
-    if (threadIdx.x == 0) {
+    if (wg_tid(wave_in_wg) == 0) {
         unsigned* bar = b.bar;
         __builtin_amdgcn_s_waitcnt(0);
         unsigned nloc = b.st[0], nx = b.st[1];
@@ -652,10 +666,10 @@
         for (int j = 0; j < 4; ++j) { v[r][j] = *(const f32x4*)(xrow + 4 * lane + 256 * j); s[r] += (v[r][j][0] + v[r][j][1]) + (v[r][j][2] + v[r][j][3]); } }
     float mean[2], rstd[2];
 #pragma unroll
-    for (int r = 0; r < 2; ++r) { mean[r] = wave_sum(s[r]) * (1.f / D); float s2 = 0.f;
+    for (int r = 0; r < 2; ++r) { mean[r] = wave_sum(s[r], lane) * (1.f / D); float s2 = 0.f;
 #pragma unroll
         for (int j = 0; j < 4; ++j) { v[r][j] = v[r][j] - mean[r]; s2 += (v[r][j][0] * v[r][j][0] + v[r][j][1] * v[r][j][1]) + (v[r][j][2] * v[r][j][2] + v[r][j][3] * v[r][j][3]); }
-        rstd[r] = 1.f / sqrtf(wave_sum(s2) * (1.f / D) + 1e-5f); }
+        rstd[r] = 1.f / sqrtf(wave_sum(s2, lane) * (1.f / D) + 1e-5f); }
 #pragma unroll
     for (int j = 0; j < 4; ++j) { const f32x4 gg = *(const f32x4*)(g + 4 * lane + 256 * j), bb = *(const f32x4*)(b + 4 * lane + 256 * j);
 #pragma unroll
@@ -669,25 +683,50 @@
 #endif
 struct Params { const float* in[25]; float* out; unsigned char* ws; };
 
+#define xcd_barrier(b) xcd_barrier_w(b, wave)
 __global__ void __launch_bounds__(NWAVES * 64) mega_fwd(Params p) {
     extern __shared__ __attribute__((aligned(16))) unsigned char lds_raw[];
     cg::grid_group grid = cg::this_grid();
     LAS unsigned char* lds = (LAS unsigned char*)lds_raw;
     const int wave = __builtin_amdgcn_readfirstlane((int)threadIdx.x >> 6);
-#define PHASE_IDS() int tid_o = threadIdx.x; asm volatile("" : "+v"(tid_o)); const int tid = tid_o, lane = tid & 63; const size_t gt = (size_t)bx * (NWAVES * 64) + tid; (void)lane; (void)gt
+#define PHASE_IDS() const float* const* pin = (const float* const*)__builtin_amdgcn_kernarg_segment_ptr(); asm volatile("" : "+s"(pin)); unsigned char* wsp = ws; asm volatile("" : "+s"(wsp)); int tid_o = wg_tid(wave); asm volatile("" : "+v"(tid_o)); const int tid = tid_o, lane = tid & 63; const size_t gt = (size_t)bx * (NWAVES * 64) + tid; (void)lane; (void)gt
     const int G = gridDim.x, bx = blockIdx.x;
     const int gw = bx * NWAVES + wave, NGW = G * NWAVES;
     const size_t NTH = (size_t)G * (NWAVES * 64);
     unsigned char* ws = p.ws;
-    const float* x = p.in[0]; const float* mem = p.in[1]; const int* positions = (const int*)p.in[2];
+#define KMAX ((float*)(wsp + WS_RS))
+#define RC ((float*)(wsp + WS_RC))
+#define RSN ((float*)(wsp + WS_RSN))
+#define SIDE ((float*)(wsp + WS_SIDE))
+#define F2T ((float*)(wsp + 1 * MiB))
+#define KRN ((float*)(wsp + WS_RS + MiB / 2))
+#define NK2 ((float*)(wsp + WS_SIDE))
+#define MEMB ((bf16_t*)(wsp + WS_MEMB))
+#define MEMKV ((bf16_t*)(wsp + WS_MEMKV))
+#define WIN ((bf16_t*)(wsp + WS_WIN))
+#define WUQ ((bf16_t*)(wsp + WS_WUQ))
+#define WUKV ((bf16_t*)(wsp + WS_WUKV))
+#define WMKV ((bf16_t*)(wsp + WS_WMKV))
+#define KR ((bf16_t*)(wsp + WS_KR))
+#define XB ((bf16_t*)(wsp + WS_XB))
+#define QM ((bf16_t*)(wsp + WS_QM))
+#define WBR ((bf16_t*)(wsp + WS_WBR))
+#define WOUT ((bf16_t*)(wsp + WS_WOUT))
+#define HB ((bf16_t*)(wsp + WS_H))
+#define GB ((bf16_t*)(wsp + WS_G))
+#define SLOT0 ((bf16_t*)(wsp + WS_SLOT0))
+#define CQ ((bf16_t*)(wsp + WS_SLOT0))
+#define CKV ((bf16_t*)(wsp + WS_SLOT0) + (size_t)T * 384)
+#define FQ ((bf16_t*)(wsp + WS_FQ))
+#define MQ ((bf16_t*)(wsp + WS_MQ))
+#define FK ((bf16_t*)(wsp + WS_FK))
+#define FV ((bf16_t*)(wsp + WS_FV))
+#define KN ((bf16_t*)(wsp + WS_KN))
+#define VM ((bf16_t*)(wsp + WS_VM))
+#define MG ((bf16_t*)(wsp + WS_MG))
+#define WA ((bf16_t*)(wsp + WS_WA))
+#define WD ((bf16_t*)(wsp + WS_WD))
     float* R = p.out;
-    float* KMAX = (float*)(ws + WS_RS); float* F2T = (float*)(ws + 1 * MiB); float* RC = (float*)(ws + WS_RC); float* RSN = (float*)(ws + WS_RSN); float* SIDE = (float*)(ws + WS_SIDE);
-    bf16_t* MEMB = (bf16_t*)(ws + WS_MEMB); bf16_t* MEMKV = (bf16_t*)(ws + WS_MEMKV);
-    bf16_t* WIN = (bf16_t*)(ws + WS_WIN); bf16_t* WUQ = (bf16_t*)(ws + WS_WUQ); bf16_t* WUKV = (bf16_t*)(ws + WS_WUKV); bf16_t* WMKV = (bf16_t*)(ws + WS_WMKV);
-    bf16_t* KR = (bf16_t*)(ws + WS_KR); bf16_t* XB = (bf16_t*)(ws + WS_XB); bf16_t* QM = (bf16_t*)(ws + WS_QM); bf16_t* WBR = (bf16_t*)(ws + WS_WBR); bf16_t* WOUT = (bf16_t*)(ws + WS_WOUT);
-    bf16_t* HB = (bf16_t*)(ws + WS_H); bf16_t* GB = (bf16_t*)(ws + WS_G); bf16_t* SLOT0 = (bf16_t*)(ws + WS_SLOT0); bf16_t* CQ = SLOT0; bf16_t* CKV = SLOT0 + (size_t)T * 384; bf16_t* FQ = (bf16_t*)(ws + WS_FQ); bf16_t* MQ = (bf16_t*)(ws + WS_MQ);
-    bf16_t* FK = (bf16_t*)(ws + WS_FK); bf16_t* FV = (bf16_t*)(ws + WS_FV); bf16_t* KN = (bf16_t*)(ws + WS_KN); bf16_t* VM = (bf16_t*)(ws + WS_VM); bf16_t* MG = (bf16_t*)(ws + WS_MG);
-    bf16_t* WA = (bf16_t*)(ws + WS_WA); bf16_t* WD = (bf16_t*)(ws + WS_WD);
     LAS float* scr = (LAS float*)(lds + wave * 16384);
     volatile LAS unsigned* MISC = (volatile LAS unsigned*)(lds + 131072 + 256);
     unsigned* barw = (unsigned*)ws;
@@ -697,54 +736,54 @@
 
 #if (PH_MASK >> 0) & 1
     { PHASE_IDS();
-    tr_mat<1>(p.in[5], D, 2 * FF, nullptr, WA, D, 64, scr, gw, NGW, lane);
-    tr_mat<0>(p.in[6], FF, D, nullptr, WD, FF, 64, scr, gw, NGW, lane);
-    tr_mat<2>(p.in[7], D, 5800, nullptr, WIN, D, 64, scr, gw, NGW, lane);
-    tr_mat<0>(p.in[10], 384, 768, p.in[9], WUQ, 384, 64, scr, gw, NGW, lane);
-    tr_mat<0>(p.in[12], 256, 1024, p.in[11], WUKV, 256, 64, scr, gw, NGW, lane);
-    tr_mat<0>(p.in[14], D, 1024, nullptr, WMKV, D, 64, scr, gw, NGW, lane);
+    tr_mat<1>(pin[5], D, 2 * FF, nullptr, WA, D, 64, scr, gw, NGW, lane);
+    tr_mat<0>(pin[6], FF, D, nullptr, WD, FF, 64, scr, gw, NGW, lane);
+    tr_mat<2>(pin[7], D, 5800, nullptr, WIN, D, 64, scr, gw, NGW, lane);
+    tr_mat<0>(pin[10], 384, 768, pin[9], WUQ, 384, 64, scr, gw, NGW, lane);
+    tr_mat<0>(pin[12], 256, 1024, pin[11], WUKV, 256, 64, scr, gw, NGW, lane);
+    tr_mat<0>(pin[14], D, 1024, nullptr, WMKV, D, 64, scr, gw, NGW, lane);
     for (size_t i = gt * 8; i < (size_t)88 * D; i += NTH * 8) *(u32x4*)(WIN + (size_t)5800 * D + i) = (u32x4){0u, 0u, 0u, 0u};
     if (gt < 32) KMAX[gt] = 0.f;
-    cvt_copy(x, XB, (size_t)T * D, gt, NTH);
-    cvt_copy(mem, MEMB, (size_t)NB * 256 * D, gt, NTH);
+    cvt_copy(pin[0], XB, (size_t)T * D, gt, NTH);
+    cvt_copy(pin[1], MEMB, (size_t)NB * 256 * D, gt, NTH);
     for (size_t i = gt; i < (size_t)T * 16; i += NTH) {
         const int row = (int)(i >> 4), f = (int)(i & 15);
         const float invf = (float)exp2(-(double)f * (13.287712379549449 / 16.0));
-        const float ang = (float)positions[row] * invf;
+        const float ang = (float)((const int*)pin[2])[row] * invf;
         const double rev = (double)ang * 0.15915494309189535; const float fr = (float)(rev - __builtin_rint(rev));
         RC[i] = __builtin_amdgcn_cosf(fr); RSN[i] = __builtin_amdgcn_sinf(fr);
     }
     }
 #endif
     grid.sync();
-    const XcdBarrier xb = xcd_barrier_post(barw, MISC);
+    const XcdBarrier xb = xcd_barrier_post(barw, MISC, wave);
 
 #if (PH_MASK >> 1) & 1
     { PHASE_IDS();
     { pg8::Gemm g{XB, WA, T, 2 * FF, D}; pg8::StaticOrder so; so.init(T, 2 * FF, G, bx);
-      pg8::EpiSwiglu E{HB, FF}; pg8::gemm_phase<pg8::EpiSwiglu, pg8::StaticOrder, true>(lds, g, so, E); }
+      pg8::EpiSwiglu E{HB, FF}; pg8::gemm_phase<pg8::EpiSwiglu, pg8::StaticOrder, true>(lds, g, so, E, wave); }
     }
 #endif
     xcd_barrier(xb);
 #if (PH_MASK >> 2) & 1
     { PHASE_IDS();
     { pg8::Gemm g{HB, WD, T, D, FF}; pg8::StaticOrder so; so.init(T, D, G, bx);
-      pg8::EpiRes E{x, R, ALPHA, 0.5f}; pg8::gemm_phase<pg8::EpiRes, pg8::StaticOrder, true>(lds, g, so, E); }
+      pg8::EpiRes E{pin[0], R, ALPHA, 0.5f}; pg8::gemm_phase<pg8::EpiRes, pg8::StaticOrder, true>(lds, g, so, E, wave); }
     }
 #endif
     xcd_barrier(xb);
 #if (PH_MASK >> 3) & 1
     { PHASE_IDS();
-    for (int m = gw; m < T; m += 2 * NGW) { if (m + NGW < T) ln_rows2(R, m, m + NGW, p.in[3], p.in[4], XB, true, lane); else ln_row(R + (size_t)m * D, p.in[3], p.in[4], R + (size_t)m * D, XB + (size_t)m * D, lane); }
+    for (int m = gw; m < T; m += 2 * NGW) { if (m + NGW < T) ln_rows2(R, m, m + NGW, pin[3], pin[4], XB, true, lane); else ln_row(R + (size_t)m * D, pin[3], pin[4], R + (size_t)m * D, XB + (size_t)m * D, lane); }
     }
 #endif
     xcd_barrier(xb);
 #if (PH_MASK >> 4) & 1
     { PHASE_IDS();
     { pg8::Gemm g{XB, WIN, T, NPROJ, D}; pg8::StaticOrder so; so.init(T, NPROJ, G, bx);
-      pg8::EpiProj E{GB, FQ, FK, FV, MQ, CQ, CKV, SIDE, p.in[8]}; pg8::gemm_phase<pg8::EpiProj, pg8::StaticOrder, true>(lds, g, so, E); }
+      pg8::EpiProj E{GB, FQ, FK, FV, MQ, CQ, CKV, SIDE, pin[8]}; pg8::gemm_phase<pg8::EpiProj, pg8::StaticOrder, true>(lds, g, so, E, wave); }
     { pg8::Gemm g{MEMB, WMKV, NB * 256, 1024, D}; pg8::StaticOrder so; so.init(NB * 256, 1024, G, (bx + 128) % G);
-      pg8::EpiPlain E{MEMKV, 1024, 1.f}; pg8::gemm_phase<pg8::EpiPlain, pg8::StaticOrder, true>(lds, g, so, E); }
+      pg8::EpiPlain E{MEMKV, 1024, 1.f}; pg8::gemm_phase<pg8::EpiPlain, pg8::StaticOrder, true>(lds, g, so, E, wave); }
     }
 #endif
     xcd_barrier(xb);
@@ -752,12 +791,12 @@
     { PHASE_IDS();
     if (bx < 32) {
         const int b = bx >> 3, h = bx & 7; LAS double* sh = (LAS double*)lds;
-        const float bfh = p.in[13][h]; float lf[16]; double loc = 0.0;
+        const float bfh = pin[13][h]; float lf[16]; double loc = 0.0;
 #pragma unroll
         for (int j = 0; j < 16; ++j) { const float xx = SIDE[((size_t)b * S + 16 * tid + j) * 40 + 32 + h] + bfh; lf[j] = fminf(xx, 0.f) - log1pf(__expf(-fabsf(xx))); loc += (double)lf[j]; }
         double incl = loc;
 #pragma unroll
-        for (int o = 1; o < 64; o <<= 1) { const double v = __shfl_up(incl, o); if (lane >= o) incl += v; }
+        for (int o = 1; o < 64; o <<= 1) { const double v = shup_d(incl, o, lane); if (lane >= o) incl += v; }
         if (lane == 63) sh[wave] = incl;
         __syncthreads();
         double run = incl - loc;
@@ -785,38 +824,42 @@
             f32x4 k0, k1; pg8::unpack8(kraw[r], k0, k1); float ks = 0.f;
 #pragma unroll
             for (int i = 0; i < 4; ++i) ks += k0[i] * k0[i] + k1[i] * k1[i];
-            ks += __shfl_xor(ks, 1); ks += __shfl_xor(ks, 2); ks += __shfl_xor(ks, 4);
+            ks += shx(ks, 1, lane); ks += shx(ks, 2, lane); ks += shx(ks, 4, lane);
             kmrun = fmaxf(kmrun, ks);
             f32x4 a0, a1, c0, c1; float sq = 0.f, sq2 = 0.f;
             pg8::unpack8(qraw[r], a0, a1); pg8::unpack8(vraw[r], c0, c1);
 #pragma unroll
             for (int i = 0; i < 4; ++i) { sq += a0[i] * a0[i] + a1[i] * a1[i]; sq2 += c0[i] * c0[i] + c1[i] * c1[i]; }
-            const float rq = 1.f / sqrtf(wave_sum(sq) * (1.f / 384.f) + 1e-6f), rkv = 1.f / sqrtf(wave_sum(sq2) * (1.f / 256.f) + 1e-6f);
+            const float rq = 1.f / sqrtf(wave_sum(sq, lane) * (1.f / 384.f) + 1e-6f), rkv = 1.f / sqrtf(wave_sum(sq2, lane) * (1.f / 256.f) + 1e-6f);
             if (lane < 48) *(u32x4*)(CQ + (size_t)m * 384 + lane * 8) = pg8::pack8(a0 * rq, a1 * rq);
             if (lane < 32) *(u32x4*)(CKV + (size_t)m * 256 + lane * 8) = pg8::pack8(c0 * rkv, c1 * rkv);
-            if (lane < 16) { KR[(size_t)m * 32 + lane] = (bf16_t)f2bf(x1[r] * cc[r] - x2[r] * ss[r]); KR[(size_t)m * 32 + 16 + lane] = (bf16_t)f2bf(x2[r] * cc[r] + x1[r] * ss[r]); } }
+            { const float y1 = x1[r] * cc[r] - x2[r] * ss[r], y2 = x2[r] * cc[r] + x1[r] * ss[r];
+              if (lane < 16) { KR[(size_t)m * 32 + lane] = (bf16_t)f2bf(y1); KR[(size_t)m * 32 + 16 + lane] = (bf16_t)f2bf(y2); }
+              float kq = y1 * y1 + y2 * y2; kq += shx(kq, 1, lane); kq += shx(kq, 2, lane); kq += shx(kq, 4, lane); kq += shx(kq, 8, lane);
+              if (lane == 0) KRN[m] = kq; } }
     }
     if ((lane & 7) == 0) atomicMax((unsigned*)KMAX + curb * 8 + (lane >> 3), __float_as_uint(kmrun));
-    tr_mat<0>(p.in[15], 512, D, nullptr, WBR, 512, 64, scr, gw, NGW, lane);
-    tr_mat<0>(p.in[16], 512, D, nullptr, WBR + (size_t)1024 * 512, 512, 64, scr, gw, NGW, lane);
-    tr_mat<0>(p.in[17], 512, D, nullptr, WBR + (size_t)2048 * 512, 512, 64, scr, gw, NGW, lane);
-    tr_mat<0>(p.in[18], D, D, nullptr, WOUT, D, 64, scr, gw, NGW, lane);
+    tr_mat<0>(pin[15], 512, D, nullptr, WBR, 512, 64, scr, gw, NGW, lane);
+    tr_mat<0>(pin[16], 512, D, nullptr, WBR + (size_t)1024 * 512, 512, 64, scr, gw, NGW, lane);
+    tr_mat<0>(pin[17], 512, D, nullptr, WBR + (size_t)2048 * 512, 512, 64, scr, gw, NGW, lane);
+    tr_mat<0>(pin[18], D, D, nullptr, WOUT, D, 64, scr, gw, NGW, lane);
     __syncthreads();
     for (int u = bx; u < NB * 4 * 32; u += G) {
         const int b = u >> 7, hm = (u >> 5) & 3, qb = u & 31;
         att::Args a{MQ + hm * 128, 512, MEMKV + hm * 128, 1024, MEMKV + hm * 128 + 64, 1024, MEMKV + 512 + hm * 128, 1024, MQ + hm * 128, 512, nullptr, nullptr, nullptr, 0.f};
-        att::attn_unit<8, 4, false, false, 1, false>(a, (long)b * S + qb * 256, (long)b * 256, 0, 4, lds);
+        att::attn_unit<8, 4, false, false, 1, false>(a, (long)b * S + qb * 256, (long)b * 256, 0, 4, lds, wave);
     }
     }
 #endif
     xcd_barrier(xb);
 #if (PH_MASK >> 6) & 1
     { PHASE_IDS();
+    for (size_t i = gt; i < (size_t)T * 8; i += NTH) NK2[i] = 0.f;
     for (int u = bx; u < 512; u += G) {
         const int v = u & 255, i = u >> 8, vcu = (v & 7) * 32 + (v >> 3), bh = vcu >> 3, s = vcu & 7;
         const int qb = (i == 0) ? s : 15 - s; const int b = bh >> 3, h = bh & 7;
         att::Args a{FQ + h * 64, 512, FK + h * 64, 512, nullptr, 0, FV + h * 64, 512, FQ + h * 64, 512, nullptr, nullptr, F2T + (size_t)bh * S, sqrtf(KMAX[bh]) * 1.001f};
-        att::attn_unit<5, 2, true, false, 2, true>(a, (long)b * S + qb * 512, (long)b * S, qb * 512, 8 * (qb + 1), lds);
+        att::attn_unit<5, 2, true, false, 2, true>(a, (long)b * S + qb * 512, (long)b * S, qb * 512, 8 * (qb + 1), lds, wave);
     }
     }
 #endif
@@ -824,19 +867,49 @@
 #if (PH_MASK >> 7) & 1
     { PHASE_IDS();
     { pg8::Gemm g{CQ, WUQ, T, 768, 384}; pg8::StaticOrder so; so.init(T, 768, G, bx);
-      pg8::EpiPlain E{QM, 768, 0.10206207261596577f * pg8::LOG2E}; pg8::gemm_phase<pg8::EpiPlain, pg8::StaticOrder, true>(lds, g, so, E); }
+      pg8::EpiPlain E{QM, 768, 0.10206207261596577f * pg8::LOG2E}; pg8::gemm_phase<pg8::EpiPlain, pg8::StaticOrder, true>(lds, g, so, E, wave); }
     { pg8::Gemm g{CKV, WUKV, T, 1024, 256}; pg8::StaticOrder so; so.init(T, 1024, G, bx);
-      pg8::EpiKvup E{KN, VM}; pg8::gemm_phase<pg8::EpiKvup, pg8::StaticOrder, true>(lds, g, so, E); }
+      pg8::EpiKvup E{KN, VM, NK2}; pg8::gemm_phase<pg8::EpiKvup, pg8::StaticOrder, true>(lds, g, so, E, wave); }
     }
 #endif
     xcd_barrier(xb);
 #if (PH_MASK >> 8) & 1
     { PHASE_IDS();
-    for (int u = bx; u < 512; u += G) {
-        const int v = u & 255, i = u >> 8, vcu = (v & 7) * 32 + (v >> 3), bh = vcu >> 3, s = vcu & 7;
-        const int qb = (i == 0) ? s : 15 - s; const int b = bh >> 3, h = bh & 7;
-        att::Args a{QM + h * 96, 768, KN + h * 64, 512, KR, 32, VM + h * 64, 512, SLOT0 + h * 64, 512, RC, RSN, nullptr, 0.f};
-        att::attn_unit<6, 2, true, true, 2, false>(a, (long)b * S + qb * 512, (long)b * S, qb * 512, 8 * (qb + 1), lds);
+    bool bounded;
+    { const int v = bx & 255, vcu = (v & 7) * 32 + (v >> 3), bh = vcu >> 3, s = vcu & 7, b = bh >> 3, h = bh & 7;
+      float km = 0.f, qm = 0.f;
+      for (int s2 = tid; s2 < S; s2 += NWAVES * 64) km = fmaxf(km, NK2[((size_t)b * S + s2) * 8 + h] + KRN[(size_t)b * S + s2]);
+      for (int r2 = tid; r2 < 1024; r2 += NWAVES * 64) { const int qb = (r2 < 512) ? s : 15 - s; float q2 = 0.f;
+          const bf16_t* qrow = QM + ((size_t)b * S + qb * 512 + (r2 & 511)) * 768 + h * 96;
+#pragma unroll
+          for (int c = 0; c < 12; ++c) { f32x4 q0, q1; pg8::unpack8(*(const u32x4*)(qrow + 8 * c), q0, q1);
+#pragma unroll
+              for (int i2 = 0; i2 < 4; ++i2) q2 += q0[i2] * q0[i2] + q1[i2] * q1[i2]; }
+          qm = fmaxf(qm, q2); }
+#pragma unroll
+      for (int o2 = 1; o2 < 64; o2 <<= 1) { km = fmaxf(km, shx(km, o2, lane)); qm = fmaxf(qm, shx(qm, o2, lane)); }
+      LAS float* shk = (LAS float*)(lds + 131072 + 1024);
+      if (lane == 0) { shk[wave] = km; shk[8 + wave] = qm; }
+      __syncthreads();
+      km = shk[0]; qm = shk[8];
+#pragma unroll
+      for (int w = 1; w < 8; ++w) { km = fmaxf(km, shk[w]); qm = fmaxf(qm, shk[8 + w]); }
+      __syncthreads();
+      bounded = (G == 256) && (sqrtf(km) * sqrtf(qm) * 1.05f < 64.f); }
+    if (bounded) {
+        for (int u = bx; u < 512; u += G) {
+            const int v = u & 255, i = u >> 8, vcu = (v & 7) * 32 + (v >> 3), bh = vcu >> 3, s = vcu & 7;
+            const int qb = (i == 0) ? s : 15 - s; const int b = bh >> 3, h = bh & 7;
+            att::Args a{QM + h * 96, 768, KN + h * 64, 512, KR, 32, VM + h * 64, 512, SLOT0 + h * 64, 512, RC, RSN, nullptr, 0.f};
+            att::attn_unit<6, 2, true, true, 2, false, true>(a, (long)b * S + qb * 512, (long)b * S, qb * 512, 8 * (qb + 1), lds, wave);
+        }
+    } else {
+        for (int u = bx; u < 512; u += G) {
+            const int v = u & 255, i = u >> 8, vcu = (v & 7) * 32 + (v >> 3), bh = vcu >> 3, s = vcu & 7;
+            const int qb = (i == 0) ? s : 15 - s; const int b = bh >> 3, h = bh & 7;
+            att::Args a{QM + h * 96, 768, KN + h * 64, 512, KR, 32, VM + h * 64, 512, SLOT0 + h * 64, 512, RC, RSN, nullptr, 0.f};
+            att::attn_unit<6, 2, true, true, 2, false, false>(a, (long)b * S + qb * 512, (long)b * S, qb * 512, 8 * (qb + 1), lds, wave);
+        }
     }
     }
 #endif
@@ -844,46 +917,78 @@
 #if (PH_MASK >> 9) & 1
     { PHASE_IDS();
     { pg8::Gemm g{SLOT0, WBR, T, D, 512}; pg8::SegOrder so; so.init(T, D, G, bx, (int)((WS_FQ - WS_SLOT0) / ATILE), (int)((WS_MQ - WS_SLOT0) / ATILE));
-      pg8::EpiBranch E{GB, MG}; pg8::gemm_phase<pg8::EpiBranch, pg8::SegOrder, true>(lds, g, so, E); }
+      pg8::EpiBranch E{GB, MG}; pg8::gemm_phase<pg8::EpiBranch, pg8::SegOrder, true>(lds, g, so, E, wave); }
     }
 #endif
     xcd_barrier(xb);
 #if (PH_MASK >> 10) & 1
     { PHASE_IDS();
     { pg8::Gemm g{MG, WOUT, T, D, D}; pg8::StaticOrder so; so.init(T, D, G, bx);
-      pg8::EpiRes E{R, R, ALPHA, 1.f}; pg8::gemm_phase<pg8::EpiRes, pg8::StaticOrder, true>(lds, g, so, E); }
+      pg8::EpiRes E{R, R, ALPHA, 1.f}; pg8::gemm_phase<pg8::EpiRes, pg8::StaticOrder, true>(lds, g, so, E, wave); }
     }
 #endif
     xcd_barrier(xb);
 #if (PH_MASK >> 11) & 1
     { PHASE_IDS();
-    for (int m = gw; m < T; m += 2 * NGW) { if (m + NGW < T) ln_rows2(R, m, m + NGW, p.in[19], p.in[20], XB, true, lane); else ln_row(R + (size_t)m * D, p.in[19], p.in[20], R + (size_t)m * D, XB + (size_t)m * D, lane); }
-    tr_mat<1>(p.in[21], D, 2 * FF, nullptr, WA, D, 64, scr, gw, NGW, lane);
-    tr_mat<0>(p.in[22], FF, D, nullptr, WD, FF, 64, scr, gw, NGW, lane);
+    for (int m = gw; m < T; m += 2 * NGW) { if (m + NGW < T) ln_rows2(R, m, m + NGW, pin[19], pin[20], XB, true, lane); else ln_row(R + (size_t)m * D, pin[19], pin[20], R + (size_t)m * D, XB + (size_t)m * D, lane); }
+    tr_mat<1>(pin[21], D, 2 * FF, nullptr, WA, D, 64, scr, gw, NGW, lane);
+    tr_mat<0>(pin[22], FF, D, nullptr, WD, FF, 64, scr, gw, NGW, lane);
     }
 #endif
     xcd_barrier(xb);
 #if (PH_MASK >> 12) & 1
     { PHASE_IDS();
     { pg8::Gemm g{XB, WA, T, 2 * FF, D}; pg8::StaticOrder so; so.init(T, 2 * FF, G, bx);
-      pg8::EpiSwiglu E{HB, FF}; pg8::gemm_phase<pg8::EpiSwiglu, pg8::StaticOrder, true>(lds, g, so, E); }
+      pg8::EpiSwiglu E{HB, FF}; pg8::gemm_phase<pg8::EpiSwiglu, pg8::StaticOrder, true>(lds, g, so, E, wave); }
     }
 #endif
     xcd_barrier(xb);
 #if (PH_MASK >> 13) & 1
     { PHASE_IDS();
     { pg8::Gemm g{HB, WD, T, D, FF}; pg8::StaticOrder so; so.init(T, D, G, bx);
-      pg8::EpiRes E{R, R, ALPHA, 0.5f}; pg8::gemm_phase<pg8::EpiRes, pg8::StaticOrder, true>(lds, g, so, E); }
+      pg8::EpiRes E{R, R, ALPHA, 0.5f}; pg8::gemm_phase<pg8::EpiRes, pg8::StaticOrder, true>(lds, g, so, E, wave); }
     }
 #endif
     xcd_barrier(xb);
 #if (PH_MASK >> 14) & 1
     { PHASE_IDS();
-    for (int m = gw; m < T; m += 2 * NGW) { if (m + NGW < T) ln_rows2(R, m, m + NGW, p.in[23], p.in[24], nullptr, true, lane); else ln_row(R + (size_t)m * D, p.in[23], p.in[24], R + (size_t)m * D, nullptr, lane); }
-    }
-#endif
-}
-
+    for (int m = gw; m < T; m += 2 * NGW) { if (m + NGW < T) ln_rows2(R, m, m + NGW, pin[23], pin[24], nullptr, true, lane); else ln_row(R + (size_t)m * D, pin[23], pin[24], R + (size_t)m * D, nullptr, lane); }
+    }
+#endif
+}
+
+#undef KMAX
+#undef RC
+#undef RSN
+#undef SIDE
+#undef F2T
+#undef KRN
+#undef NK2
+#undef MEMB
+#undef MEMKV
+#undef WIN
+#undef WUQ
+#undef WUKV
+#undef WMKV
+#undef KR
+#undef XB
+#undef QM
+#undef WBR
+#undef WOUT
+#undef HB
+#undef GB
+#undef SLOT0
+#undef CQ
+#undef CKV
+#undef FQ
+#undef MQ
+#undef FK
+#undef FV
+#undef KN
+#undef VM
+#undef MG
+#undef WA
+#undef WD
 extern "C" void kernel_launch(void* const* d_in, const int* in_sizes, int n_in, void* d_out, int out_size, void* d_ws, size_t ws_size, hipStream_t stream) {
     static int grid = 0;
     if (grid == 0) {
```

After: 2.681 ms, median of 2. 2.7% less time.
